# Kernel tuning notes

Hardware: AMD Instinct MI355X
Metric: run time of the kernel (lower is better)

Reference implementation:

```python
"""One inference step (DEPTH trunk layers) of a hybrid causal decoder with parallel head groups,
run for a prompt group and a sample group that share the same parameter arrays.

Layer: h = RMSNorm(x); z = h @ w_in (one combined projection, columns partitioned among mixers);
  A: width-4 causal depthwise conv + RG-LRU (Griffin), gated by gelu branch      -> W_A channels
  B: dilated sliding-window attention, patterns (128,1),(512,4),(2048,16), keys gathered by stride,
     patterns merged by softmax-denominator weighting, shared T5 relative bias      -> W_B channels
  C: multi-scale causal mean pooling (2,4,8,16) minus token, per-group linear, per-channel scale -> W_C
  D: gated linear attention (GLA), low-rank forget gate, per-head RMSNorm, swish output gate -> W_D
  x += RMSNorm(concat(A,B,C,D) @ w_out); x += RMSNorm(relu(RMSNorm(x) @ w_up)^2 @ w_down)

Inputs: x_prompt (BATCH, SEQ, D_MODEL), x_sample (DEC_BATCH, DEC_SEQ, D_MODEL),
  state_lru_h (DEPTH, DEC_BATCH, W_A), state_lru_conv (DEPTH, DEC_BATCH, CONV_W-1, W_A),
  cache_win_k, cache_win_v (DEPTH, DEC_BATCH, min(WIN_MAX, PAST_LEN), H_B, HD_B) oldest row first,
  state_pool (DEPTH, DEC_BATCH, POOL_HIST, W_C), state_gla (DEPTH, DEC_BATCH, H_D, DK_D, DV_D), weights.

Returns (y_prompt (BATCH, SEQ, D_MODEL), y_sample (DEC_BATCH, DEC_SEQ, D_MODEL),
  p_lru_h (DEPTH, BATCH, W_A), p_lru_conv (DEPTH, BATCH, CONV_W-1, W_A),
  p_win_k, p_win_v (DEPTH, BATCH, min(WIN_MAX, SEQ), H_B, HD_B), p_pool (DEPTH, BATCH, POOL_HIST, W_C),
  p_gla (DEPTH, BATCH, H_D, DK_D, DV_D),
  s_lru_h (DEPTH, DEC_BATCH, W_A), s_lru_conv (DEPTH, DEC_BATCH, CONV_W-1, W_A),
  s_win_k, s_win_v (DEPTH, DEC_BATCH, DEC_SEQ, H_B, HD_B) = new rows appended to the window buffer
  (oldest DEC_SEQ rows dropped), s_pool (DEPTH, DEC_BATCH, POOL_HIST, W_C),
  s_gla (DEPTH, DEC_BATCH, H_D, DK_D, DV_D)).
"""
import math
import jax
import jax.numpy as jnp
from jax import lax
import numpy as np

D_MODEL = 1024
BATCH = 1
SEQ = 16384
DEPTH = 2
DEC_BATCH = 32
DEC_SEQ = 1
PAST_LEN = 16384

MIX = D_MODEL
W_A = MIX // 4
H_A = 4
HB_A = W_A // H_A
CONV_W = 4
LRU_C = 8.0
W_B = MIX // 4
H_B = 4
HD_B = W_B // H_B
PATTERNS = ((128, 1), (512, 4), (2048, 16))
WIN_MAX = 2048
Q_BLOCK = 128
N_BUCKETS = 32
MAX_EXACT = 16
NEG_INF = -1e30
W_C = MIX // 4
POOL_WINDOWS = (2, 4, 8, 16)
G_C = W_C // len(POOL_WINDOWS)
POOL_HIST = 15
W_D = MIX - W_A - W_B - W_C
H_D = 4
DV_D = W_D // H_D
DK_D = DV_D // 2
GLA_RANK = 16
GLA_TAU = 16.0
GLA_CHUNK = 64
D_FF = 4 * D_MODEL
EPS = 1e-6
IN_SIZES = (W_A, W_A, W_B, W_B, W_B, W_C, H_D * DK_D, H_D * DK_D, W_D, W_D, GLA_RANK)
N_IN = sum(IN_SIZES)


def _split_points():
    pts, acc = [], 0
    for s in IN_SIZES[:-1]:
        acc += s
        pts.append(acc)
    return pts


def _dilated_offsets():
    return np.concatenate([np.arange(w // d + 1) * d for w, d in PATTERNS]).astype(np.int32)


def _t5_bucket(dist):
    n = np.maximum(dist, 1).astype(np.float32)
    large = MAX_EXACT + (np.log(n / MAX_EXACT) / np.log(WIN_MAX / MAX_EXACT)
                         * (N_BUCKETS - MAX_EXACT)).astype(np.int32)
    large = np.minimum(np.maximum(large, MAX_EXACT), N_BUCKETS - 1)
    return np.where(dist < MAX_EXACT, dist, large).astype(np.int32)


def rmsnorm(x, g):
    xf = x.astype(jnp.float32)
    y = xf * lax.rsqrt(jnp.mean(xf * xf, axis=-1, keepdims=True) + EPS)
    return (y * g.astype(jnp.float32)).astype(x.dtype)


def causal_conv(u_hist, u, w, b):
    T = u.shape[1]
    ext = jnp.concatenate([u_hist.astype(u.dtype), u], axis=1)
    out = b + w[0] * ext[:, 0:T]
    for j in range(1, CONV_W):
        out = out + w[j] * ext[:, j:j + T]
    return out, ext[:, -(CONV_W - 1):]


def rg_lru(u, h0, wa, ba, wx, bx, lam):
    B, T, _ = u.shape
    ub = u.reshape(B, T, H_A, HB_A)
    r = jax.nn.sigmoid(jnp.einsum('bthi,hij->bthj', ub, wa).reshape(B, T, W_A) + ba).astype(jnp.float32)
    gi = jax.nn.sigmoid(jnp.einsum('bthi,hij->bthj', ub, wx).reshape(B, T, W_A) + bx).astype(jnp.float32)
    log_a = -LRU_C * jax.nn.softplus(-lam.astype(jnp.float32)) * r
    a = jnp.exp(log_a)
    inp = jnp.sqrt(-jnp.expm1(2.0 * log_a)) * (gi * u.astype(jnp.float32))

    def step(h, ab):
        a_t, b_t = ab
        h = a_t * h + b_t
        return h, h

    h_last, hs = lax.scan(step, h0.astype(jnp.float32), (jnp.moveaxis(a, 1, 0), jnp.moveaxis(inp, 1, 0)))
    return jnp.moveaxis(hs, 0, 1), h_last


def dilated_attend(q, k_span, v_span, q_idx, q_pos, bias):
    dist = jnp.asarray(_dilated_offsets())
    idx = q_idx[:, None] - dist[None, :]
    valid = (q_pos[:, None] - dist[None, :] >= 0) & (idx >= 0)
    idx = jnp.clip(idx, 0, k_span.shape[1] - 1)
    kg = jnp.take(k_span, idx, axis=1)
    vg = jnp.take(v_span, idx, axis=1)
    logits = jnp.einsum('bqhd,bqkhd->bhqk', q, kg).astype(jnp.float32) * (HD_B ** -0.5)
    logits = logits + bias[None, :, None, :]
    logits = jnp.where(valid[None, None], logits, NEG_INF)
    probs = jax.nn.softmax(logits, axis=-1).astype(v_span.dtype)
    return jnp.einsum('bhqk,bqkhd->bqhd', probs, vg)


def dilated_attn_prompt(q, k, v, bias):
    B, T, H, hd = q.shape
    pad = jnp.zeros((B, WIN_MAX, H, hd), k.dtype)
    k_pad = jnp.concatenate([pad, k], axis=1)
    v_pad = jnp.concatenate([pad, v], axis=1)
    span = WIN_MAX + Q_BLOCK
    q_idx = WIN_MAX + jnp.arange(Q_BLOCK)

    def block(i):
        s = i * Q_BLOCK
        qb = lax.dynamic_slice_in_dim(q, s, Q_BLOCK, axis=1)
        kb = lax.dynamic_slice_in_dim(k_pad, s, span, axis=1)
        vb = lax.dynamic_slice_in_dim(v_pad, s, span, axis=1)
        return dilated_attend(qb, kb, vb, q_idx, s + jnp.arange(Q_BLOCK), bias)

    out = lax.map(block, jnp.arange(T // Q_BLOCK))
    return jnp.moveaxis(out, 0, 1).reshape(B, T, H, hd)


def dilated_attn_cached(q, k, v, k_buf, v_buf, pos0, bias):
    L = k_buf.shape[1]
    T = q.shape[1]
    k_all = jnp.concatenate([k_buf.astype(k.dtype), k], axis=1)
    v_all = jnp.concatenate([v_buf.astype(v.dtype), v], axis=1)
    return dilated_attend(q, k_all, v_all, L + jnp.arange(T), pos0 + jnp.arange(T), bias)


def pool_mix(u_hist, u, pos0, w_pool, scale):
    B, T, W = u.shape
    ext = jnp.concatenate([u_hist.astype(u.dtype), u], axis=1)
    c = jnp.cumsum(ext.astype(jnp.float32), axis=1)
    c = jnp.concatenate([jnp.zeros((B, 1, W), jnp.float32), c], axis=1)
    end = c[:, POOL_HIST + 1:]
    pos = (pos0 + jnp.arange(T)).astype(jnp.float32)
    means = []
    for g, w in enumerate(POOL_WINDOWS):
        sl = slice(g * G_C, (g + 1) * G_C)
        start = c[:, POOL_HIST + 1 - w:POOL_HIST + 1 - w + T, sl]
        cnt = jnp.minimum(float(w), pos + 1.0)[None, :, None]
        means.append((end[..., sl] - start) / cnt)
    pooled = jnp.concatenate(means, axis=-1) - u.astype(jnp.float32)
    y = jnp.einsum('btgc,gcd->btgd', pooled.reshape(B, T, len(POOL_WINDOWS), G_C),
                   w_pool.astype(jnp.float32)).reshape(B, T, W) * scale.astype(jnp.float32)
    return y.astype(u.dtype), ext[:, -POOL_HIST:]


def gla_recurrent(q, k, v, g, s0, chunk):
    B, T, H, DK = q.shape
    n = T // chunk

    def to_chunks(t):
        return jnp.moveaxis(t.reshape(B, n, chunk, H, t.shape[-1]), 1, 0)

    mask = jnp.tril(jnp.ones((chunk, chunk), dtype=bool))

    def step(S, inp):
        qc, kc, vc, gc = inp
        b = jnp.cumsum(gc, axis=1)
        qb = qc * jnp.exp(b)
        kb = kc * jnp.exp(-b)
        att = jnp.where(mask, jnp.einsum('bihd,bjhd->bhij', qb, kb), 0.0)
        o = jnp.einsum('bhij,bjhv->bihv', att, vc) + jnp.einsum('bihd,bhdv->bihv', qb, S)
        bl = b[:, -1]
        S = jnp.exp(bl)[..., None] * S + jnp.einsum('bjhd,bjhv->bhdv', kc * jnp.exp(bl[:, None] - b), vc)
        return S, o

    S, o = lax.scan(step, s0, (to_chunks(q), to_chunks(k), to_chunks(v), to_chunks(g)))
    return jnp.moveaxis(o, 0, 1).reshape(B, T, H, v.shape[-1]), S


def trunk_layer(x, pos0, lru_h0, conv_hist, pool_hist, gla_s0, attn_fn, p):
    B, T, _ = x.shape
    dt = x.dtype
    h = rmsnorm(x, p['norm_pre_mix'])
    z = h @ p['w_in']
    a_u, a_g, b_q, b_k, b_v, c_u, d_q, d_k, d_v, d_r, d_lr = jnp.split(z, _split_points(), axis=-1)

    u, conv_new = causal_conv(conv_hist, a_u, p['conv_w'], p['conv_b'])
    hs, h_new = rg_lru(u, lru_h0, p['lru_wa'], p['lru_ba'], p['lru_wx'], p['lru_bx'], p['lru_lambda'])
    y_a = (hs * jax.nn.gelu(a_g.astype(jnp.float32))).astype(dt)

    k_b = b_k.reshape(B, T, H_B, HD_B)
    v_b = b_v.reshape(B, T, H_B, HD_B)
    y_b = attn_fn(b_q.reshape(B, T, H_B, HD_B), k_b, v_b).reshape(B, T, W_B).astype(dt)

    y_c, pool_new = pool_mix(pool_hist, c_u, pos0, p['pool_w'], p['pool_scale'])

    qd = d_q.astype(jnp.float32).reshape(B, T, H_D, DK_D) * (DK_D ** -0.5)
    kd = d_k.astype(jnp.float32).reshape(B, T, H_D, DK_D)
    vd = d_v.astype(jnp.float32).reshape(B, T, H_D, DV_D)
    gd = (jax.nn.log_sigmoid((d_lr @ p['gla_w_lr'] + p['gla_b']).astype(jnp.float32)) / GLA_TAU)
    gd = gd.reshape(B, T, H_D, DK_D)
    od, s_new = gla_recurrent(qd, kd, vd, gd, gla_s0.astype(jnp.float32), math.gcd(T, GLA_CHUNK))
    od = od * lax.rsqrt(jnp.mean(od * od, axis=-1, keepdims=True) + EPS)
    y_d = (od.reshape(B, T, W_D) * p['gla_norm'].astype(jnp.float32)
           * jax.nn.silu(d_r.astype(jnp.float32))).astype(dt)

    mix = jnp.concatenate([y_a, y_b, y_c, y_d], axis=-1) @ p['w_out']
    x = x + rmsnorm(mix, p['norm_post_mix'])
    hm = rmsnorm(x, p['norm_pre_mlp'])
    m = jnp.square(jax.nn.relu(hm @ p['w_up'])) @ p['w_down']
    x = x + rmsnorm(m, p['norm_post_mlp'])
    return x, (h_new, conv_new, k_b, v_b, pool_new, s_new)


def setup_inputs(seed: int = 0) -> dict:
    key = jax.random.key(seed)
    ks = jax.random.split(key, 32)
    f32 = jnp.float32

    def nrm(k, shape, s):
        return s * jax.random.normal(k, shape, f32)

    L_s = min(WIN_MAX, PAST_LEN)
    a0 = jax.random.uniform(ks[30], (DEPTH, W_A), f32, 0.9, 0.999)
    sg = a0 ** (1.0 / LRU_C)
    lam = jnp.log(sg) - jnp.log1p(-sg)
    return {
        'x_prompt': nrm(ks[0], (BATCH, SEQ, D_MODEL), 1.0),
        'x_sample': nrm(ks[1], (DEC_BATCH, DEC_SEQ, D_MODEL), 1.0),
        'state_lru_h': nrm(ks[2], (DEPTH, DEC_BATCH, W_A), 0.5),
        'state_lru_conv': nrm(ks[3], (DEPTH, DEC_BATCH, CONV_W - 1, W_A), 1.0),
        'cache_win_k': nrm(ks[4], (DEPTH, DEC_BATCH, L_s, H_B, HD_B), 1.0),
        'cache_win_v': nrm(ks[5], (DEPTH, DEC_BATCH, L_s, H_B, HD_B), 1.0),
        'state_pool': nrm(ks[6], (DEPTH, DEC_BATCH, POOL_HIST, W_C), 1.0),
        'state_gla': nrm(ks[7], (DEPTH, DEC_BATCH, H_D, DK_D, DV_D), 0.5),
        'norm_pre_mix': 1.0 + nrm(ks[8], (DEPTH, D_MODEL), 0.02),
        'norm_post_mix': 1.0 + nrm(ks[9], (DEPTH, D_MODEL), 0.02),
        'norm_pre_mlp': 1.0 + nrm(ks[10], (DEPTH, D_MODEL), 0.02),
        'norm_post_mlp': 1.0 + nrm(ks[11], (DEPTH, D_MODEL), 0.02),
        'w_in': nrm(ks[12], (DEPTH, D_MODEL, N_IN), D_MODEL ** -0.5),
        'conv_w': nrm(ks[13], (DEPTH, CONV_W, W_A), CONV_W ** -0.5),
        'conv_b': nrm(ks[14], (DEPTH, W_A), 0.01),
        'lru_wa': nrm(ks[15], (DEPTH, H_A, HB_A, HB_A), HB_A ** -0.5),
        'lru_ba': nrm(ks[16], (DEPTH, W_A), 0.01),
        'lru_wx': nrm(ks[17], (DEPTH, H_A, HB_A, HB_A), HB_A ** -0.5),
        'lru_bx': nrm(ks[18], (DEPTH, W_A), 0.01),
        'lru_lambda': lam,
        'rel_bias': nrm(ks[19], (N_BUCKETS, H_B), 0.5),
        'pool_w': nrm(ks[20], (DEPTH, len(POOL_WINDOWS), G_C, G_C), G_C ** -0.5),
        'pool_scale': 1.0 + nrm(ks[21], (DEPTH, W_C), 0.02),
        'gla_w_lr': nrm(ks[22], (DEPTH, GLA_RANK, H_D * DK_D), GLA_RANK ** -0.5),
        'gla_b': nrm(ks[23], (DEPTH, H_D * DK_D), 0.01),
        'gla_norm': 1.0 + nrm(ks[24], (DEPTH, W_D), 0.02),
        'w_out': nrm(ks[25], (DEPTH, MIX, D_MODEL), MIX ** -0.5),
        'w_up': nrm(ks[26], (DEPTH, D_MODEL, D_FF), D_MODEL ** -0.5),
        'w_down': nrm(ks[27], (DEPTH, D_FF, D_MODEL), D_FF ** -0.5),
    }


def reference(x_prompt, x_sample, state_lru_h, state_lru_conv, cache_win_k, cache_win_v, state_pool,
              state_gla, norm_pre_mix, norm_post_mix, norm_pre_mlp, norm_post_mlp, w_in, conv_w, conv_b,
              lru_wa, lru_ba, lru_wx, lru_bx, lru_lambda, rel_bias, pool_w, pool_scale, gla_w_lr, gla_b,
              gla_norm, w_out, w_up, w_down):
    bucket = _t5_bucket(_dilated_offsets())
    bias = jnp.take(rel_bias.astype(jnp.float32), jnp.asarray(bucket), axis=0).T
    Bp, Tp = x_prompt.shape[0], x_prompt.shape[1]
    L_p = min(WIN_MAX, Tp)
    xp, xs = x_prompt, x_sample
    p_states, s_states = [], []
    for l in range(DEPTH):
        prm = {
            'norm_pre_mix': norm_pre_mix[l], 'norm_post_mix': norm_post_mix[l],
            'norm_pre_mlp': norm_pre_mlp[l], 'norm_post_mlp': norm_post_mlp[l],
            'w_in': w_in[l], 'conv_w': conv_w[l], 'conv_b': conv_b[l],
            'lru_wa': lru_wa[l], 'lru_ba': lru_ba[l], 'lru_wx': lru_wx[l], 'lru_bx': lru_bx[l],
            'lru_lambda': lru_lambda[l], 'pool_w': pool_w[l], 'pool_scale': pool_scale[l],
            'gla_w_lr': gla_w_lr[l], 'gla_b': gla_b[l], 'gla_norm': gla_norm[l],
            'w_out': w_out[l], 'w_up': w_up[l], 'w_down': w_down[l],
        }
        xp, (ph, pc, pk, pv, pp, pg) = trunk_layer(
            xp, 0,
            jnp.zeros((Bp, W_A), state_lru_h.dtype),
            jnp.zeros((Bp, CONV_W - 1, W_A), xp.dtype),
            jnp.zeros((Bp, POOL_HIST, W_C), xp.dtype),
            jnp.zeros((Bp, H_D, DK_D, DV_D), state_gla.dtype),
            lambda q, k, v: dilated_attn_prompt(q, k, v, bias), prm)
        p_states.append((ph.astype(state_lru_h.dtype), pc, pk[:, -L_p:], pv[:, -L_p:], pp,
                         pg.astype(state_gla.dtype)))
        kc, vc = cache_win_k[l], cache_win_v[l]
        xs, (sh, sc, sk, sv, sp, sgs) = trunk_layer(
            xs, PAST_LEN, state_lru_h[l], state_lru_conv[l], state_pool[l], state_gla[l],
            lambda q, k, v, kc=kc, vc=vc: dilated_attn_cached(q, k, v, kc, vc, PAST_LEN, bias), prm)
        s_states.append((sh.astype(state_lru_h.dtype), sc, sk, sv, sp, sgs.astype(state_gla.dtype)))
    p_h, p_conv, p_k, p_v, p_pool, p_gla = (jnp.stack(z, axis=0) for z in zip(*p_states))
    s_h, s_conv, s_k, s_v, s_pool, s_gla = (jnp.stack(z, axis=0) for z in zip(*s_states))
    return (xp, xs, p_h, p_conv, p_k, p_v, p_pool, p_gla, s_h, s_conv, s_k, s_v, s_pool, s_gla)
```

## Files before the change

kernel.hip:

```cpp
#include <hip/hip_runtime.h>
#include <hip/hip_cooperative_groups.h>
#include <cstdio>
#include <cstdint>
namespace cg = cooperative_groups;
namespace pg8 {
#define PG8_LAS __attribute__((address_space(3)))
typedef unsigned short bf16_t;
typedef short bf16x8 __attribute__((ext_vector_type(8)));
typedef float f32x4 __attribute__((ext_vector_type(4)));
typedef unsigned u32x4 __attribute__((ext_vector_type(4)));
constexpr int BM = 256, BK = 64, HALF = 128, HTB = HALF * BK * 2  , STAGE_BYTES = 8 * HTB, NXCD = 8, WGM = 8;

__host__ __device__ __forceinline__ int lds_byte(int r, int c) { const int st = (r >> 4) * 2 + (c >> 5), rr = r & 15, cc = c & 31, ob = rr * 64 + cc * 2; return st * 1024 + (ob ^ (((ob >> 9) & 1) << 5)); }
__host__ __device__ __forceinline__ void stage_rc(int b, int& R, int& C) { const int st = b / 1024, sb = b % 1024, swz = sb ^ (((sb >> 9) & 1) << 5); R = (st >> 1) * 16 + swz / 64; C = (st & 1) * 32 + (swz % 64) / 2; }
__host__ __device__ __forceinline__ int perm32(int rho) { const int n = rho >> 4, i = rho & 15; return 8 * (i >> 2) + 4 * n + (i & 3); }

struct Unit { int pm, pn; };
struct Gemm { const bf16_t* A; const bf16_t* Bt; int M, N, K; };

struct StaticOrder {
    int nM, nN, nwg, G, c;
    __host__ __device__ void init(int M, int N, int G_, int c_) { nM = M / BM; nN = N / BM; nwg = nM * nN; G = G_; c = c_; }
    __host__ __device__ bool next(int i, Unit& u) const {
        const long L = (long)i * G + c; if (L >= nwg) return false;
        int wgid = (int)L; { const int q = nwg / NXCD, r = nwg % NXCD, xcd = wgid % NXCD, off = wgid / NXCD; wgid = (xcd < r ? xcd * (q + 1) : r * (q + 1) + (xcd - r) * q) + off; }
        const int nig = WGM * nN, gid = wgid / nig, fm = gid * WGM, gsz = (nM - fm) < WGM ? (nM - fm) : WGM;
        u.pm = fm + ((wgid % nig) % gsz); u.pn = (wgid % nig) / gsz; return true;
    }
    __device__ __forceinline__ void a_ready(const Unit&) const {}
    __device__ __forceinline__ void done(const Unit&) const {}
};

__device__ __forceinline__ unsigned cvt_pk_bf16(float lo, float hi) { unsigned r; asm volatile("v_cvt_pk_bf16_f32 %0, %1, %2" : "=v"(r) : "v"(lo), "v"(hi)); return r; }
template <int ACT> struct EpiScaleBf16 {
    static constexpr bool PERM = true, AFTER_DRAIN = false;
    bf16_t* O; int ldc; const float* rscale;
    __device__ __forceinline__ void operator()(const f32x4 (&acc)[2][2][4][2], const Unit& u, int wr, int wc, int fr, int fq) const {
        const int row0 = u.pm * BM + wr * 64 + fr; const int col0 = u.pn * BM + wc * 32 + 8 * fq;
#pragma unroll
        for (int ai = 0; ai < 2; ++ai)
#pragma unroll
            for (int m = 0; m < 4; ++m) { const int row = row0 + ai * HALF + m * 16; const float sc = rscale[row]; bf16_t* rowp = O + (size_t)row * ldc + col0;
#pragma unroll
                for (int bj = 0; bj < 2; ++bj) { f32x4 v0 = acc[ai][bj][m][0] * sc, v1 = acc[ai][bj][m][1] * sc;
                    if (ACT == 1) {
#pragma unroll
                        for (int e = 0; e < 4; ++e) { const float a = fmaxf(v0[e], 0.f), b = fmaxf(v1[e], 0.f); v0[e] = a * a; v1[e] = b * b; } }
                    u32x4 w; w.x = cvt_pk_bf16(v0[0], v0[1]); w.y = cvt_pk_bf16(v0[2], v0[3]); w.z = cvt_pk_bf16(v1[0], v1[1]); w.w = cvt_pk_bf16(v1[2], v1[3]);
                    *(u32x4*)(rowp + bj * HALF) = w; } }
    }
};
struct EpiF32 {
    static constexpr bool PERM = true, AFTER_DRAIN = false;
    float* O; int ldc;
    __device__ __forceinline__ void operator()(const f32x4 (&acc)[2][2][4][2], const Unit& u, int wr, int wc, int fr, int fq) const {
        const int row0 = u.pm * BM + wr * 64 + fr; const int col0 = u.pn * BM + wc * 32 + 8 * fq;
#pragma unroll
        for (int ai = 0; ai < 2; ++ai)
#pragma unroll
            for (int m = 0; m < 4; ++m) { float* rowp = O + (size_t)(row0 + ai * HALF + m * 16) * ldc + col0;
#pragma unroll
                for (int bj = 0; bj < 2; ++bj) { *(f32x4*)(rowp + bj * HALF) = acc[ai][bj][m][0]; *(f32x4*)(rowp + bj * HALF + 4) = acc[ai][bj][m][1]; } }
    }
};

template <class Epi, class Sched, bool ALIGN_EPI = false, bool SP2 = false>
__device__ __forceinline__ void gemm_phase(PG8_LAS unsigned char* lds, const Gemm g, const Sched& S, const Epi& E) {
    int tid_l = threadIdx.x; asm volatile("" : "+v"(tid_l));
    const int tid = tid_l, wid = __builtin_amdgcn_readfirstlane(tid >> 6), lane = tid & 63, wr = wid >> 2, wc = wid & 3, fr = lane & 15, fq = lane >> 4;
    const int K = g.K, nt = K / BK;
    unsigned voffA, voffB;
    { int R, C; stage_rc(tid * 16, R, C); const int Rb = Epi::PERM ? ((R & ~31) + perm32(R & 31)) : R;
        voffA = (unsigned)(R * K + C) * 2u; voffB = (unsigned)(Rb * K + C) * 2u; }
    const size_t rstep = (size_t)64 * K * 2;
    const size_t kstep = (size_t)(BK * 2);
    const size_t hstep = (size_t)HALF * K * 2;
    const size_t tstep = 2 * hstep;
    const unsigned ldsw = (unsigned)wid * 1024u;
    const int aoff = lds_byte(wr * 64 + fr, fq * 8), boff = lds_byte(wc * 32 + fr, fq * 8);
#define PG8_SA(b, h) (((b) * 2 + (h)) * HTB)
#define PG8_SB(b, h) ((4 + (b) * 2 + (h)) * HTB)
#define PG8_STAGE(bufoff, gbase, voff) do { _Pragma("unroll") for (int _i = 0; _i < 2; ++_i) \
        __builtin_amdgcn_global_load_lds((const unsigned*)((const char*)(gbase) + (size_t)_i * rstep + (voff)), (PG8_LAS unsigned*)(lds + (bufoff) + ldsw + _i * 8192), 16, 0, 0); } while (0)
#define PG8_LDA(dst, b, h) do { _Pragma("unroll") for (int m = 0; m < 4; ++m) _Pragma("unroll") for (int k = 0; k < 2; ++k) dst[m][k] = *(const PG8_LAS bf16x8*)(lds + PG8_SA(b, h) + aoff + m * 2048 + k * 1024); } while (0)
#define PG8_LDB(dst, b, h) do { _Pragma("unroll") for (int n = 0; n < 2; ++n) _Pragma("unroll") for (int k = 0; k < 2; ++k) dst[n][k] = *(const PG8_LAS bf16x8*)(lds + PG8_SB(b, h) + boff + n * 2048 + k * 1024); } while (0)
#define PG8_MMA(ai, bj, At, Bt) do { __builtin_amdgcn_s_setprio(1); _Pragma("unroll") for (int m = 0; m < 4; ++m) _Pragma("unroll") for (int n = 0; n < 2; ++n) _Pragma("unroll") for (int k = 0; k < 2; ++k) \
        acc[ai][bj][m][n] = __builtin_amdgcn_mfma_f32_16x16x32_bf16(Bt[n][k], At[m][k], acc[ai][bj][m][n], 0, 0, 0); __builtin_amdgcn_s_setprio(0); } while (0)
#define PG8_WAIT_V(n) asm volatile("s_waitcnt vmcnt(" #n ")" ::: "memory")
#define PG8_WAIT_L(n) asm volatile("s_waitcnt lgkmcnt(" #n ")" ::: "memory")
#define PG8_BAR __builtin_amdgcn_s_barrier()
#define PG8_SCHED __builtin_amdgcn_sched_barrier(0)
    Unit cur, nxt; int ui = 0;
    if (!S.next(0, cur)) return;
    f32x4 acc[2][2][4][2];
#pragma unroll
    for (int a = 0; a < 2; ++a)
#pragma unroll
        for (int b = 0; b < 2; ++b)
#pragma unroll
            for (int m = 0; m < 4; ++m)
#pragma unroll
                for (int n = 0; n < 2; ++n) acc[a][b][m][n] = (f32x4){0.f, 0.f, 0.f, 0.f};
    bf16x8 At[4][2], B0[2][2], B1[2][2];
    const char* cA = (const char*)g.A + (size_t)cur.pm * tstep; const char* cB = (const char*)g.Bt + (size_t)cur.pn * tstep;
    S.a_ready(cur);
    if constexpr (SP2) {
        PG8_STAGE(PG8_SB(0, 0), cB, voffB); PG8_STAGE(PG8_SB(0, 1), cB + hstep, voffB); PG8_STAGE(PG8_SA(0, 0), cA, voffA); PG8_STAGE(PG8_SA(0, 1), cA + hstep, voffA);
        if (wr == 1) PG8_BAR;
        PG8_WAIT_V(2); PG8_BAR;
        PG8_STAGE(PG8_SB(1, 0), cB + kstep, voffB); PG8_STAGE(PG8_SA(1, 0), cA + kstep, voffA); PG8_STAGE(PG8_SB(1, 1), cB + hstep + kstep, voffB);
        PG8_WAIT_V(6); PG8_BAR;
    } else {
        PG8_STAGE(PG8_SB(0, 0), cB, voffB); PG8_STAGE(PG8_SA(0, 0), cA, voffA); PG8_STAGE(PG8_SB(0, 1), cB + hstep, voffB); PG8_STAGE(PG8_SA(0, 1), cA + hstep, voffA);
        if (wr == 1) PG8_BAR;
        PG8_WAIT_V(4); PG8_BAR;
        PG8_STAGE(PG8_SB(1, 0), cB + kstep, voffB); PG8_STAGE(PG8_SA(1, 0), cA + kstep, voffA); PG8_STAGE(PG8_SB(1, 1), cB + hstep + kstep, voffB);
        PG8_WAIT_V(6); PG8_BAR;
    }
    for (;;) {
        const bool has_next = S.next(ui + 1, nxt);
        const char* nA = has_next ? (const char*)g.A + (size_t)nxt.pm * tstep : cA; const char* nB = has_next ? (const char*)g.Bt + (size_t)nxt.pn * tstep : cB;
        for (int t = 0; t < nt; t += 2) {
            const bool last = (t == nt - 2);
            const char* a1 = cA + (size_t)(t + 1) * kstep;
            const char* a2 = last ? nA : cA + (size_t)(t + 2) * kstep; const char* b2 = last ? nB : cB + (size_t)(t + 2) * kstep;
            const char* a3 = a2 + kstep; const char* b3 = b2 + kstep;
            if (last && has_next) S.a_ready(nxt);
            if constexpr (SP2) {
            PG8_LDB(B0, 0, 0); PG8_LDB(B1, 0, 1); PG8_SCHED; PG8_LDA(At, 0, 0); PG8_STAGE(PG8_SA(1, 1), a1 + hstep, voffA);
            PG8_WAIT_V(8); PG8_WAIT_L(0); PG8_BAR; PG8_MMA(0, 0, At, B0); PG8_MMA(0, 1, At, B1); PG8_BAR; PG8_SCHED;
            PG8_LDA(At, 0, 1); PG8_STAGE(PG8_SB(0, 0), b2, voffB); PG8_STAGE(PG8_SB(0, 1), b2 + hstep, voffB); PG8_STAGE(PG8_SA(0, 0), a2, voffA);
            PG8_WAIT_V(8); PG8_WAIT_L(0); PG8_BAR; PG8_MMA(1, 0, At, B0); PG8_MMA(1, 1, At, B1); PG8_BAR; PG8_SCHED;
            PG8_LDB(B0, 1, 0); PG8_LDB(B1, 1, 1); PG8_SCHED; PG8_LDA(At, 1, 0); PG8_STAGE(PG8_SA(0, 1), a2 + hstep, voffA);
            PG8_WAIT_V(8); PG8_WAIT_L(0); PG8_BAR; PG8_MMA(0, 0, At, B0); PG8_MMA(0, 1, At, B1); PG8_BAR; PG8_SCHED;
            PG8_LDA(At, 1, 1); PG8_STAGE(PG8_SB(1, 0), b3, voffB); PG8_STAGE(PG8_SB(1, 1), b3 + hstep, voffB); PG8_STAGE(PG8_SA(1, 0), a3, voffA);
            PG8_WAIT_V(8); PG8_WAIT_L(0); PG8_BAR; PG8_MMA(1, 0, At, B0); PG8_MMA(1, 1, At, B1); PG8_BAR; PG8_SCHED;
            } else {
            PG8_LDB(B0, 0, 0); PG8_SCHED; PG8_LDA(At, 0, 0); PG8_STAGE(PG8_SA(1, 1), a1 + hstep, voffA);
            PG8_WAIT_L(8); PG8_BAR; PG8_WAIT_L(0); PG8_MMA(0, 0, At, B0); PG8_BAR; PG8_SCHED;
            PG8_LDB(B1, 0, 1); PG8_STAGE(PG8_SB(0, 0), b2, voffB);
            PG8_BAR; PG8_WAIT_L(0); PG8_MMA(0, 1, At, B1); PG8_BAR;
            PG8_LDA(At, 0, 1); PG8_STAGE(PG8_SA(0, 0), a2, voffA);
            PG8_BAR; PG8_WAIT_L(0); PG8_MMA(1, 0, At, B0); PG8_BAR; PG8_SCHED;
            PG8_STAGE(PG8_SB(0, 1), b2 + hstep, voffB);
            PG8_WAIT_V(6); PG8_BAR; PG8_MMA(1, 1, At, B1); PG8_BAR;
            PG8_LDB(B0, 1, 0); PG8_SCHED; PG8_LDA(At, 1, 0); PG8_STAGE(PG8_SA(0, 1), a2 + hstep, voffA);
            PG8_WAIT_L(8); PG8_BAR; PG8_WAIT_L(0); PG8_MMA(0, 0, At, B0); PG8_BAR; PG8_SCHED;
            PG8_LDB(B1, 1, 1); PG8_STAGE(PG8_SB(1, 0), b3, voffB);
            PG8_BAR; PG8_WAIT_L(0); PG8_MMA(0, 1, At, B1); PG8_BAR;
            PG8_LDA(At, 1, 1); PG8_STAGE(PG8_SA(1, 0), a3, voffA);
            PG8_BAR; PG8_WAIT_L(0); PG8_MMA(1, 0, At, B0); PG8_BAR; PG8_SCHED;
            PG8_STAGE(PG8_SB(1, 1), b3 + hstep, voffB);
            PG8_WAIT_V(6); PG8_BAR; PG8_MMA(1, 1, At, B1); PG8_BAR;
            }
        }
        if constexpr (ALIGN_EPI) { if (wr == 0) PG8_BAR; }
        if constexpr (!Epi::AFTER_DRAIN) { E(acc, cur, wr, wc, fr, fq); S.done(cur); }
        if (!has_next) break;
#pragma unroll
        for (int a = 0; a < 2; ++a)
#pragma unroll
            for (int b = 0; b < 2; ++b)
#pragma unroll
                for (int m = 0; m < 4; ++m)
#pragma unroll
                    for (int n = 0; n < 2; ++n) acc[a][b][m][n] = (f32x4){0.f, 0.f, 0.f, 0.f};
        cur = nxt; cA = nA; cB = nB; ++ui;
        if constexpr (ALIGN_EPI) { if (wr == 1) PG8_BAR; }
    }
    PG8_WAIT_V(0);
    if constexpr (!ALIGN_EPI) { if (wr == 0) PG8_BAR; }
    PG8_BAR;
    if constexpr (Epi::AFTER_DRAIN) { E.fused(acc, cur, wr, wc, fr, fq, lds, wid, lane); S.done(cur); }
#undef PG8_SA
#undef PG8_SB
#undef PG8_STAGE
#undef PG8_LDA
#undef PG8_LDB
#undef PG8_MMA
#undef PG8_WAIT_V
#undef PG8_WAIT_L
#undef PG8_BAR
#undef PG8_SCHED
}
}

#define GAS __attribute__((address_space(1)))
#define LAS __attribute__((address_space(3)))
typedef unsigned short bf16_t;
typedef float f32x4 __attribute__((ext_vector_type(4)));
typedef unsigned u32x4 __attribute__((ext_vector_type(4)));
typedef unsigned u32x2 __attribute__((ext_vector_type(2)));

constexpr int NT = 512, NWAVES = 8;
constexpr int DM = 1024, TP = 16384, NB = 32, MROWS = 16640, NROWS = TP + NB, NZ = 2304, NIN = 2320, FF = 4096;
constexpr float EPS = 1e-6f;
constexpr int C_AU = 0, C_AG = 256, C_BQ = 512, C_BK = 768, C_BV = 1024, C_CU = 1280, C_DQ = 1536, C_DK = 1664, C_DV = 1792, C_DR = 2048;
enum { I_XP = 0, I_XS, I_SLH, I_SLC, I_CK, I_CV, I_SPOOL, I_SGLA, I_NPREMIX, I_NPOSTMIX, I_NPREMLP, I_NPOSTMLP, I_WIN, I_CONVW, I_CONVB, I_WA, I_BA, I_WX, I_BX, I_LAM, I_RELB, I_POOLW, I_POOLS, I_WLR, I_GLAB, I_GLAN, I_WOUT, I_WUP, I_WDOWN, N_INPUTS };
constexpr size_t O_YP = 0, O_YS = O_YP + (size_t)TP * DM, O_PH = O_YS + NB * DM, O_PC = O_PH + 2 * 256, O_PK = O_PC + 2 * 3 * 256, O_PV = O_PK + 2 * 2048 * 256,
                 O_PP = O_PV + 2 * 2048 * 256, O_PG = O_PP + 2 * 15 * 256, O_SH = O_PG + 2 * 8192, O_SC = O_SH + 2 * NB * 256, O_SK = O_SC + 2 * NB * 3 * 256,
                 O_SV = O_SK + 2 * NB * 256, O_SP = O_SV + 2 * NB * 256, O_SG = O_SP + 2 * NB * 15 * 256, O_END = O_SG + 2 * NB * 8192;
static_assert(O_END == 19801600, "output size");
constexpr size_t MiB = 1u << 20;
constexpr size_t WS_CTL = 0, CTL_ZERO_BYTES = 1 * MiB;
constexpr size_t WS_WIN = 2 * MiB, WS_WOUT = 11 * MiB, WS_WUP = 15 * MiB, WS_WDN = 31 * MiB;
constexpr size_t WS_XB = 47 * MiB, WS_Z = 80 * MiB, WS_Y = 154 * MiB, WS_MIX = 187 * MiB, WS_U = 252 * MiB;
constexpr size_t WS_RSTD = 382 * MiB, WS_DLR = 383 * MiB, WS_HLOC = 385 * MiB, WS_PCUM = 401 * MiB, WS_LAGG = 417 * MiB;
constexpr size_t WS_GDS = 419 * MiB, WS_GDEC = 427 * MiB, WS_GB = 428 * MiB, WS_BIAS = 436 * MiB, WS_PART = 437 * MiB, WS_VT = 438 * MiB, WS_END = 463 * MiB;
constexpr int CW_BAR = 4096;
constexpr int LDS_BYTES = 147456, MISC_OFF = 131072 + 320;

__constant__ unsigned char BUCKET[387] = {
0,1,2,3,4,5,6,7,8,9,10,11,12,13,14,15,16,16,16,16,16,16,17,17,17,17,17,17,17,17,18,18,18,18,18,18,18,18,18,18,19,19,19,19,19,19,19,19,19,19,19,19,19,19,20,20,20,20,20,20,20,20,20,20,20,20,20,20,20,20,20,20,20,21,21,21,21,21,21,21,21,21,21,21,21,21,21,21,21,21,21,21,21,21,21,21,21,21,21,22,22,22,22,22,22,22,22,22,22,22,22,22,22,22,22,22,22,22,22,22,22,22,22,22,22,22,22,22,22,
0,4,8,12,16,16,17,17,18,18,19,19,19,19,20,20,20,20,20,21,21,21,21,21,21,22,22,22,22,22,22,22,22,22,23,23,23,23,23,23,23,23,23,23,23,23,24,24,24,24,24,24,24,24,24,24,24,24,24,24,24,24,25,25,25,25,25,25,25,25,25,25,25,25,25,25,25,25,25,25,25,25,25,26,26,26,26,26,26,26,26,26,26,26,26,26,26,26,26,26,26,26,26,26,26,26,26,26,26,26,26,26,26,27,27,27,27,27,27,27,27,27,27,27,27,27,27,27,27,
0,16,18,19,20,21,21,22,22,23,23,23,24,24,24,24,25,25,25,25,25,26,26,26,26,26,26,26,26,27,27,27,27,27,27,27,27,27,27,28,28,28,28,28,28,28,28,28,28,28,28,28,29,29,29,29,29,29,29,29,29,29,29,29,29,29,29,29,29,29,30,30,30,30,30,30,30,30,30,30,30,30,30,30,30,30,30,30,30,30,30,30,30,30,30,31,31,31,31,31,31,31,31,31,31,31,31,31,31,31,31,31,31,31,31,31,31,31,31,31,31,31,31,31,31,31,31,31,31};

#define XB_TMO      128
#define XB_XCNT(j)  (256  + 64 * (j))
#define XB_XSUB(j)  (1280 + 64 * (j))
#define XB_XGEN(j)  (2304 + 64 * (j))
#define XB_TOP      3328
#define XB_TOPGEN   3392
#define XCD_BAR_WORDS 3456
#define XB_SPIN_CAP (1u << 18)
__device__ __forceinline__ unsigned xb_ld(unsigned* p)              { return __hip_atomic_load(p, __ATOMIC_RELAXED, __HIP_MEMORY_SCOPE_AGENT); }
__device__ __forceinline__ unsigned xb_add(unsigned* p, unsigned v) { return __hip_atomic_fetch_add(p, v, __ATOMIC_RELAXED, __HIP_MEMORY_SCOPE_AGENT); }
__device__ __forceinline__ unsigned xb_xcc_id() { return (unsigned)__builtin_amdgcn_s_getreg((3 << 11) | 20) & 0xFu; }
#define XB_SPIN(cond, bar) do { unsigned _sp = 0; while (cond) { __builtin_amdgcn_s_sleep(1); \
    if ((++_sp & 255u) == 0u) { if (xb_ld(&(bar)[XB_TMO])) break; if (_sp > XB_SPIN_CAP) { atomicAdd(&(bar)[XB_TMO], 1u); break; } } } } while (0)
struct XcdBarrier { unsigned* bar; unsigned x; volatile LAS unsigned* st; };
__device__ __forceinline__ XcdBarrier xcd_barrier_post(unsigned* bar, volatile LAS unsigned* st) {
    XcdBarrier b; b.bar = bar; b.x = xb_xcc_id(); b.st = st;
    if (threadIdx.x == 0) (void)xb_add(&bar[XB_XCNT(b.x)], 1u);
    return b;
}
__device__ __forceinline__ void xcd_barrier_complete(unsigned* bar, unsigned x, unsigned& nloc, unsigned& nx) {
    const unsigned G = gridDim.x * gridDim.y * gridDim.z;
    unsigned sum, cnt, mine, sp = 0u;
    for (;;) {
        sum = 0u; cnt = 0u; mine = 0u;
#pragma unroll
        for (unsigned j = 0; j < 16; ++j) { const unsigned c = xb_ld(&bar[XB_XCNT(j)]); sum += c; cnt += (c > 0u) ? 1u : 0u; mine = (j == x) ? c : mine; }
        if (sum == G) break;
        __builtin_amdgcn_s_sleep(1);
        if ((++sp & 255u) == 0u) { if (xb_ld(&bar[XB_TMO])) break; if (sp > XB_SPIN_CAP) { atomicAdd(&bar[XB_TMO], 1u); break; } }
    }
    nloc = mine > 0u ? mine : 1u; nx = cnt > 0u ? cnt : 1u;
}
__device__ __forceinline__ void xcd_barrier(const XcdBarrier& b) {
    asm volatile("s_waitcnt vmcnt(0)" ::: "memory");
    __syncthreads();
    if (threadIdx.x == 0) {
        unsigned* bar = b.bar;
        __builtin_amdgcn_s_waitcnt(0);
        unsigned nloc = b.st[0], nx = b.st[1];
        if (nloc == 0u) { xcd_barrier_complete(bar, b.x, nloc, nx); b.st[0] = nloc; b.st[1] = nx; }
        const unsigned old = xb_add(&bar[XB_XSUB(b.x)], 1u);
        const unsigned gen = old / nloc;
        if (old + 1u == (gen + 1u) * nloc) {
            __builtin_amdgcn_fence(__ATOMIC_RELEASE, "agent");
            asm volatile("s_waitcnt vmcnt(0)" ::: "memory");
            const unsigned og = xb_add(&bar[XB_TOP], 1u);
            const unsigned tg = og / nx;
            if (og + 1u == (tg + 1u) * nx) xb_add(&bar[XB_TOPGEN], 1u);
            else XB_SPIN(xb_ld(&bar[XB_TOPGEN]) == tg, bar);
            __builtin_amdgcn_fence(__ATOMIC_ACQUIRE, "agent");
            xb_add(&bar[XB_XGEN(b.x)], 1u);
            asm volatile("s_waitcnt vmcnt(0)" ::: "memory");
        } else {
            XB_SPIN(xb_ld(&bar[XB_XGEN(b.x)]) == gen, bar);
            __builtin_amdgcn_fence(__ATOMIC_ACQUIRE, "agent");
            asm volatile("s_waitcnt vmcnt(0)" ::: "memory");
        }
    }
    __syncthreads();
}

#define LDS_WAIT() asm volatile("s_waitcnt lgkmcnt(0)" ::: "memory")
__device__ __forceinline__ float bf2f(bf16_t b) { return __uint_as_float((unsigned)b << 16); }
__device__ __forceinline__ float bflo(unsigned w) { return __uint_as_float(w << 16); }
__device__ __forceinline__ float bfhi(unsigned w) { return __uint_as_float(w & 0xffff0000u); }
__device__ __forceinline__ unsigned f2bf(float f) { unsigned u = __float_as_uint(f); return (u + 0x7fffu + ((u >> 16) & 1u)) >> 16; }
__device__ __forceinline__ unsigned pk2(float lo, float hi) { return f2bf(lo) | (f2bf(hi) << 16); }
__device__ __forceinline__ float wave_sum(float v) {
#pragma unroll
    for (int o = 1; o < 64; o <<= 1) v += __shfl_xor(v, o);
    return v;
}
__device__ __forceinline__ float wave_max(float v) {
#pragma unroll
    for (int o = 1; o < 64; o <<= 1) v = fmaxf(v, __shfl_xor(v, o));
    return v;
}
__device__ __forceinline__ float sigmoidf_(float x) { return 1.0f / (1.0f + __expf(-x)); }
__device__ __forceinline__ float logsigmoidf_(float x) { return fminf(x, 0.f) - log1pf(__expf(-fabsf(x))); }
__device__ __forceinline__ float gelu_tanh(float x) { const float u = 0.7978845608028654f * (x + 0.044715f * x * x * x); return 0.5f * x * (1.0f + tanhf(u)); }
__device__ __forceinline__ float siluf_(float x) { return x / (1.0f + __expf(-x)); }

struct Args { const float* in[N_INPUTS]; float* out; unsigned char* ws; };

__device__ __forceinline__ void p0_transpose_item(const float* W, int ldw, int K, int Ncols, const float* kscale, bf16_t* WT, LAS float* scr, int item, int lane) {
    const int nblk = Ncols / 32, kb = item / nblk, nb = item % nblk, k0 = 64 * kb, n0 = 32 * nb;
#pragma unroll 8
    for (int i = 0; i < 32; ++i) { const int kk = 2 * i + (lane >> 5); const float s = kscale ? kscale[k0 + kk] : 1.0f; scr[kk * 33 + (lane & 31)] = W[(size_t)(k0 + kk) * ldw + n0 + (lane & 31)] * s; }
    LDS_WAIT(); asm volatile("" ::: "memory");
    const int c = lane & 7;
#pragma unroll
    for (int j = 0; j < 4; ++j) { const int n = (lane >> 3) + 8 * j; const LAS float* s = scr + (8 * c) * 33 + n;
        u32x4 o; o.x = pk2(s[0 * 33], s[1 * 33]); o.y = pk2(s[2 * 33], s[3 * 33]); o.z = pk2(s[4 * 33], s[5 * 33]); o.w = pk2(s[6 * 33], s[7 * 33]);
        *(u32x4*)(WT + (size_t)(n0 + n) * K + k0 + 8 * c) = o; }
    LDS_WAIT(); asm volatile("" ::: "memory");
}

template <bool HAS_MIX, bool WANT_DLR>
__device__ __forceinline__ void rowpass(LAS unsigned char* lds, const float* xsrcP, const float* xsrcS, float* xdst, const float* mix, const float* gpost,
                                        const float* gpre_next, const float* win_next, bf16_t* XB, float* RSTD, float* DLR, int gw, int NGW, int tid) {
    const int lane = tid & 63;
    LAS float* WLT = (LAS float*)lds;
    if (WANT_DLR) {
        for (int idx = tid; idx < 16384; idx += NT) { const int k = idx >> 4, j = idx & 15; WLT[j * 1028 + k] = gpre_next[k] * win_next[(size_t)k * NIN + NZ + j]; }
        __syncthreads();
    }
    for (int row = gw; row < NROWS; row += NGW) {
        const float* xs = (row < TP) ? xsrcP + (size_t)row * DM : xsrcS + (size_t)(row - TP) * DM;
        f32x4 v[4];
#pragma unroll
        for (int j = 0; j < 4; ++j) v[j] = *(const f32x4*)(xs + 4 * lane + 256 * j);
        if (HAS_MIX) {
            f32x4 mv[4]; float s = 0.f;
#pragma unroll
            for (int j = 0; j < 4; ++j) { mv[j] = *(const f32x4*)(mix + (size_t)row * DM + 4 * lane + 256 * j); s += (mv[j].x * mv[j].x + mv[j].y * mv[j].y) + (mv[j].z * mv[j].z + mv[j].w * mv[j].w); }
            const float rm = rsqrtf(wave_sum(s) * (1.0f / DM) + EPS);
#pragma unroll
            for (int j = 0; j < 4; ++j) { const f32x4 g = *(const f32x4*)(gpost + 4 * lane + 256 * j); v[j] = v[j] + mv[j] * rm * g; }
        }
        if (xdst) {
#pragma unroll
            for (int j = 0; j < 4; ++j) *(f32x4*)(xdst + (size_t)row * DM + 4 * lane + 256 * j) = v[j];
        }
        float s2 = 0.f;
#pragma unroll
        for (int j = 0; j < 4; ++j) s2 += (v[j].x * v[j].x + v[j].y * v[j].y) + (v[j].z * v[j].z + v[j].w * v[j].w);
        const float rstd = rsqrtf(wave_sum(s2) * (1.0f / DM) + EPS);
        if (lane == 0) RSTD[row] = rstd;
#pragma unroll
        for (int j = 0; j < 4; ++j) { u32x2 w; w.x = pk2(v[j].x, v[j].y); w.y = pk2(v[j].z, v[j].w); *(u32x2*)(XB + (size_t)row * DM + 4 * lane + 256 * j) = w; }
        if (WANT_DLR) {
            float mine = 0.f; int lo = 4 * lane; asm volatile("" : "+v"(lo));
#pragma unroll
            for (int jj = 0; jj < 16; ++jj) {
                float a = 0.f;
#pragma unroll
                for (int j = 0; j < 4; ++j) { const f32x4 w = *(const LAS f32x4*)(WLT + jj * 1028 + lo + 256 * j); a += (v[j].x * w.x + v[j].y * w.y) + (v[j].z * w.z + v[j].w * w.w); }
                a = wave_sum(a);
                if ((lo >> 2) == jj) mine = a;
            }
            if (lane < 16) DLR[(size_t)row * 16 + lane] = mine * rstd;
        }
    }
    if (WANT_DLR) __syncthreads();
}

struct LayerP {
    const float *conv_w, *conv_b, *wa, *ba, *wx, *bx, *lam, *pool_w, *pool_s, *w_lr, *gla_b, *gla_n;
    const float *slh, *slc, *ck, *cv, *spool, *sgla;
    int l;
};
struct WsP { bf16_t *XB, *Z, *Y, *U; float *MIX, *RSTD, *DLR, *HLOC, *PCUM, *LA, *LH, *HIN, *GDS, *GDEC, *GB, *BIAS; };

constexpr int XS = 68;

__device__ __forceinline__ void lru_local(LAS unsigned char* lds, int tile, const LayerP& L, const WsP& W, float* out, int tid) {
    asm volatile("" : "+v"(tid));
    LAS float* XT = (LAS float*)lds;
    const int ch = tid & 255, half = tid >> 8, h = ch >> 6, j = ch & 63;
    const int t0 = tile * 64 + half * 32;
    const bf16_t* zc = W.Z + C_AU + ch;
    const float w0 = L.conv_w[ch], w1 = L.conv_w[256 + ch], w2 = L.conv_w[512 + ch], w3 = L.conv_w[768 + ch], cb = L.conv_b[ch];
    float am3 = (t0 >= 3) ? bf2f(zc[(size_t)(t0 - 3) * NZ]) : 0.f, am2 = (t0 >= 3) ? bf2f(zc[(size_t)(t0 - 2) * NZ]) : 0.f, am1 = (t0 >= 3) ? bf2f(zc[(size_t)(t0 - 1) * NZ]) : 0.f;
    float u[32];
#pragma unroll
    for (int tok = 0; tok < 32; ++tok) { const float a0 = bf2f(zc[(size_t)(t0 + tok) * NZ]); u[tok] = cb + w0 * am3 + w1 * am2 + w2 * am1 + w3 * a0; am3 = am2; am2 = am1; am1 = a0;
        XT[ch * XS + half * 32 + tok] = u[tok]; }
    if (tile == 255 && half == 1) { float* o = out + O_PC + (size_t)L.l * 768 + ch; o[0] = am3; o[256] = am2; o[512] = am1; }
    __syncthreads();
    float r[32], gi[32];
#pragma unroll
    for (int tok = 0; tok < 32; ++tok) { r[tok] = 0.f; gi[tok] = 0.f; }
    const float* wa = L.wa + h * 4096 + j; const float* wx = L.wx + h * 4096 + j;
    for (int i = 0; i < 64; ++i) {
        const float a_ = wa[i * 64], x_ = wx[i * 64];
        const LAS f32x4* xr = (const LAS f32x4*)(XT + (h * 64 + i) * XS + half * 32);
#pragma unroll
        for (int q = 0; q < 8; ++q) { const f32x4 xv = xr[q];
#pragma unroll
            for (int e = 0; e < 4; ++e) { r[4 * q + e] += xv[e] * a_; gi[4 * q + e] += xv[e] * x_; } }
    }
    const float ba = L.ba[ch], bx = L.bx[ch], c8 = -8.0f * log1pf(__expf(-L.lam[ch]));
    float P = 1.f, hl = 0.f;
#pragma unroll
    for (int tok = 0; tok < 32; ++tok) {
        const float rr = sigmoidf_(r[tok] + ba), gg = sigmoidf_(gi[tok] + bx), la = c8 * rr, a = __expf(la);
        const float inp = sqrtf(-expm1f(2.0f * la)) * (gg * u[tok]);
        hl = a * hl + inp; P *= a;
        W.HLOC[(size_t)(t0 + tok) * 256 + ch] = hl; W.PCUM[(size_t)(t0 + tok) * 256 + ch] = P;
    }
    const int seg = tile * 2 + half;
    W.LA[seg * 256 + ch] = P; W.LH[seg * 256 + ch] = hl;
    __syncthreads();
}

__device__ __forceinline__ void gla_local(LAS unsigned char* lds, int c, const LayerP& L, const WsP& W, int tid) {
    asm volatile("" : "+v"(tid));
    LAS float* Bc = (LAS float*)lds;
    LAS float* Kd = Bc + 8192;
    LAS float* Vs = Kd + 8192;
    const int t0 = c * 64;
    {
        const int n = tid & 127, q = tid >> 7;
        float wl[16];
#pragma unroll
        for (int jj = 0; jj < 16; ++jj) wl[jj] = L.w_lr[jj * 128 + n];
        const float gb = L.gla_b[n];
        for (int tt = 0; tt < 16; ++tt) { const int tok = q * 16 + tt; const float* d = W.DLR + (size_t)(t0 + tok) * 16; float a = gb;
#pragma unroll
            for (int jj = 0; jj < 16; ++jj) a += d[jj] * wl[jj];
            Bc[tok * 128 + n] = logsigmoidf_(a) * (1.0f / 16.0f); }
    }
    __syncthreads();
    if (tid < 128) { float s = 0.f; for (int tok = 0; tok < 64; ++tok) { s += Bc[tok * 128 + tid]; Bc[tok * 128 + tid] = s; W.GB[(size_t)(t0 + tok) * 128 + tid] = s; } }
    for (int idx = tid; idx < 64 * 16; idx += NT) { const int tok = idx >> 4, c8 = idx & 15; const u32x4 v = *(const u32x4*)(W.Z + (size_t)(t0 + tok) * NZ + C_DK + c8 * 8); LAS float* o = Kd + tok * 128 + c8 * 8;
        o[0] = bflo(v.x); o[1] = bfhi(v.x); o[2] = bflo(v.y); o[3] = bfhi(v.y); o[4] = bflo(v.z); o[5] = bfhi(v.z); o[6] = bflo(v.w); o[7] = bfhi(v.w); }
    for (int idx = tid; idx < 64 * 32; idx += NT) { const int tok = idx >> 5, c8 = idx & 31; const u32x4 v = *(const u32x4*)(W.Z + (size_t)(t0 + tok) * NZ + C_DV + c8 * 8); LAS float* o = Vs + tok * 256 + c8 * 8;
        o[0] = bflo(v.x); o[1] = bfhi(v.x); o[2] = bflo(v.y); o[3] = bfhi(v.y); o[4] = bflo(v.z); o[5] = bfhi(v.z); o[6] = bflo(v.w); o[7] = bfhi(v.w); }
    __syncthreads();
    for (int idx = tid; idx < 8192; idx += NT) { const int n = idx & 127; Kd[idx] *= __expf(Bc[63 * 128 + n] - Bc[idx]); }
    __syncthreads();
    {
        const int h = tid >> 7, dk = (tid & 127) >> 2, dv0 = (tid & 3) * 16;
        float acc[16];
#pragma unroll
        for (int e = 0; e < 16; ++e) acc[e] = 0.f;
        for (int jt = 0; jt < 64; ++jt) { const float kd = Kd[jt * 128 + h * 32 + dk]; const LAS f32x4* vp = (const LAS f32x4*)(Vs + jt * 256 + h * 64 + dv0);
#pragma unroll
            for (int q = 0; q < 4; ++q) { const f32x4 vv = vp[q];
#pragma unroll
                for (int e = 0; e < 4; ++e) acc[4 * q + e] += kd * vv[e]; } }
        float* o = W.GDS + ((size_t)(c * 4 + h) * 32 + dk) * 64 + dv0;
#pragma unroll
        for (int q = 0; q < 4; ++q) *(f32x4*)(o + 4 * q) = (f32x4){acc[4 * q], acc[4 * q + 1], acc[4 * q + 2], acc[4 * q + 3]};
        if ((tid & 3) == 0) W.GDEC[c * 128 + h * 32 + dk] = __expf(Bc[63 * 128 + h * 32 + dk]);
    }
    __syncthreads();
}

__device__ __forceinline__ void pool_tile(LAS unsigned char* lds, int tile, const LayerP& L, const WsP& W, float* out, int tid) {
    asm volatile("" : "+v"(tid));
    LAS float* PT = (LAS float*)lds;
    LAS bf16_t* CU = (LAS bf16_t*)(lds + 256 * XS * 4);
    const int t0 = tile * 64;
    for (int idx = tid; idx < 79 * 32; idx += NT) { const int r = idx >> 5, c8 = idx & 31; const int t = t0 - 15 + r;
        u32x4 v = (u32x4){0u, 0u, 0u, 0u}; if (t >= 0) v = *(const u32x4*)(W.Z + (size_t)t * NZ + C_CU + c8 * 8);
        *(LAS u32x4*)(CU + r * 256 + c8 * 8) = v; }
    __syncthreads();
    const int ch = tid & 255, half = tid >> 8, g = ch >> 6, w = 2 << g;
    if (tile == 255) { for (int r = 64 + half; r < 79; r += 2) out[O_PP + (size_t)L.l * 3840 + (r - 64) * 256 + ch] = bf2f(CU[r * 256 + ch]); }
    for (int tok = 0; tok < 32; ++tok) { const int tl = half * 32 + tok, t = t0 + tl; float s = 0.f;
        for (int i = 0; i < w; ++i) s += bf2f(CU[(15 + tl - i) * 256 + ch]);
        const float cnt = (float)((t + 1 < w) ? (t + 1) : w);
        PT[ch * XS + tl] = s / cnt - bf2f(CU[(15 + tl) * 256 + ch]); }
    __syncthreads();
    float acc[32];
#pragma unroll
    for (int tok = 0; tok < 32; ++tok) acc[tok] = 0.f;
    const float* wp = L.pool_w + g * 4096 + (ch & 63);
    for (int i = 0; i < 64; ++i) { const float w_ = wp[i * 64]; const LAS f32x4* xr = (const LAS f32x4*)(PT + (g * 64 + i) * XS + half * 32);
#pragma unroll
        for (int q = 0; q < 8; ++q) { const f32x4 xv = xr[q];
#pragma unroll
            for (int e = 0; e < 4; ++e) acc[4 * q + e] += xv[e] * w_; } }
    const float sc = L.pool_s[ch];
#pragma unroll
    for (int tok = 0; tok < 32; ++tok) W.Y[(size_t)(t0 + half * 32 + tok) * DM + 512 + ch] = (bf16_t)f2bf(acc[tok] * sc);
    __syncthreads();
}

__device__ __forceinline__ void unpack8(const u32x4 v, float* d) { d[0] = bflo(v.x); d[1] = bfhi(v.x); d[2] = bflo(v.y); d[3] = bfhi(v.y); d[4] = bflo(v.z); d[5] = bfhi(v.z); d[6] = bflo(v.w); d[7] = bfhi(v.w); }

typedef short bf16x8s __attribute__((ext_vector_type(8)));
constexpr int VT_LDS_STRIDE = 258;
__device__ __forceinline__ void vt_repack(LAS unsigned char* lds, int tile, const WsP& W, bf16_t* VT, int tid) {
    asm volatile("" : "+v"(tid));
    LAS bf16_t* VL = (LAS bf16_t*)lds;
    const int t0 = tile * 64;
    for (int idx = tid; idx < 64 * 128; idx += NT) { const int tok = idx >> 7, c2 = idx & 127;
        *(LAS unsigned*)(VL + tok * VT_LDS_STRIDE + 2 * c2) = *(const unsigned*)(W.Z + (size_t)(t0 + tok) * NZ + C_BV + 2 * c2); }
    __syncthreads();
#pragma unroll 4
    for (int k = 0; k < 24; ++k) {
        const int idx = tid + NT * k, p = idx >> 12, rem = idx & 4095, c = rem & 255, gq = rem >> 8;
        const int d = 1 << (2 * p);
        const int tb = (p == 0) ? 4 * gq : ((p == 1) ? (gq & 3) + 16 * (gq >> 2) : gq);
        const int di = (p == 0) ? t0 + 4 * gq : ((p == 1) ? (gq & 3) * (TP / 4) + t0 / 4 + 4 * (gq >> 2) : gq * (TP / 16) + t0 / 16);
        const unsigned e0 = VL[(tb) * VT_LDS_STRIDE + c], e1 = VL[(tb + d) * VT_LDS_STRIDE + c], e2 = VL[(tb + 2 * d) * VT_LDS_STRIDE + c], e3 = VL[(tb + 3 * d) * VT_LDS_STRIDE + c];
        u32x2 w; w.x = e0 | (e1 << 16); w.y = e2 | (e3 << 16);
        *(u32x2*)(VT + ((size_t)(p * 256 + c)) * TP + di) = w;
    }
    __syncthreads();
}
struct AttnFrag { bf16x8s k[2][2]; u32x2 v[4][2]; };
template <int P>
__device__ __forceinline__ AttnFrag attn_load(const bf16_t* Zk, const bf16_t* VTp, int ub0, int r, int pr, int q, int g) {
    constexpr int d = 1 << (2 * P);
    AttnFrag f;
#pragma unroll
    for (int tl = 0; tl < 2; ++tl) {
        const int kb = 2 * pr + tl;
        int pos = r + d * (ub0 + 16 * kb + q); pos = pos < 0 ? 0 : (pos > TP - 1 ? TP - 1 : pos);
        const bf16_t* kp = Zk + (size_t)pos * NZ;
        f.k[tl][0] = *(const bf16x8s*)(kp); f.k[tl][1] = *(const bf16x8s*)(kp + 32);
        int u4 = ub0 + 16 * kb + 4 * g; u4 = u4 < 0 ? 0 : (u4 > TP / d - 4 ? TP / d - 4 : u4);
        const bf16_t* vp = VTp + r * (TP / d) + u4;
#pragma unroll
        for (int nb = 0; nb < 4; ++nb) f.v[nb][tl] = *(const u32x2*)(vp + (size_t)nb * 16 * TP);
    }
    return f;
}
template <int P>
__device__ __forceinline__ void attn_compute(const AttnFrag& f, const bf16x8s (&qf)[2], const LAS float* BLp, int jb, int jmax, int pr, f32x4 (&oacc)[4], float& m, float& l) {
    f32x4 sA = (f32x4){0.f, 0.f, 0.f, 0.f}, sB = (f32x4){0.f, 0.f, 0.f, 0.f};
    sA = __builtin_amdgcn_mfma_f32_16x16x32_bf16(f.k[0][0], qf[0], sA, 0, 0, 0); sA = __builtin_amdgcn_mfma_f32_16x16x32_bf16(f.k[0][1], qf[1], sA, 0, 0, 0);
    sB = __builtin_amdgcn_mfma_f32_16x16x32_bf16(f.k[1][0], qf[0], sB, 0, 0, 0); sB = __builtin_amdgcn_mfma_f32_16x16x32_bf16(f.k[1][1], qf[1], sB, 0, 0, 0);
    const int jA0 = jb - 32 * pr;
    bool vA[4], vB[4]; float mx = -1.0e30f;
#pragma unroll
    for (int e = 0; e < 4; ++e) {
        const int jA = jA0 - e, jB = jA0 - 16 - e;
        vA[e] = (unsigned)jA <= (unsigned)jmax; vB[e] = (unsigned)jB <= (unsigned)jmax;
        sA[e] = vA[e] ? sA[e] * 0.125f + BLp[jA] : -1.0e30f; sB[e] = vB[e] ? sB[e] * 0.125f + BLp[jB] : -1.0e30f;
        mx = fmaxf(mx, fmaxf(sA[e], sB[e]));
    }
    mx = fmaxf(mx, __shfl_xor(mx, 16)); mx = fmaxf(mx, __shfl_xor(mx, 32));
    const float mn = fmaxf(m, mx), alpha = __expf(m - mn);
    m = mn;
    float pA[4], pB[4], rs = 0.f;
#pragma unroll
    for (int e = 0; e < 4; ++e) { pA[e] = vA[e] ? __expf(sA[e] - mn) : 0.f; pB[e] = vB[e] ? __expf(sB[e] - mn) : 0.f; rs += pA[e] + pB[e]; }
    l = l * alpha + rs;
    union { bf16x8s v; unsigned u[4]; } pf;
    pf.u[0] = pk2(pA[0], pA[1]); pf.u[1] = pk2(pA[2], pA[3]); pf.u[2] = pk2(pB[0], pB[1]); pf.u[3] = pk2(pB[2], pB[3]);
#pragma unroll
    for (int nb = 0; nb < 4; ++nb) {
        union { bf16x8s v; unsigned u[4]; } vf; vf.u[0] = f.v[nb][0].x; vf.u[1] = f.v[nb][0].y; vf.u[2] = f.v[nb][1].x; vf.u[3] = f.v[nb][1].y;
        oacc[nb] = oacc[nb] * alpha;
        oacc[nb] = __builtin_amdgcn_mfma_f32_16x16x32_bf16(vf.v, pf.v, oacc[nb], 0, 0, 0);
    }
}
template <int P>
__device__ __forceinline__ void attn_pattern(const WsP& W, const bf16_t* VT, const LAS float* BL, int h, int t0, int rho, int q, int g, const bf16x8s (&qf)[2], f32x4 (&oacc)[4], float& m, float& l) {
    constexpr int d = 1 << (2 * P), a = 16 >> (2 * P), NP = (P == 0) ? 12 : ((P == 1) ? 6 : 5);
    const int r = rho & (d - 1), uq0 = (t0 + rho) >> (2 * P), ub0 = (uq0 - 128) & ~15, off = uq0 - 128 - ub0;
    const int uqi = uq0 + a * q, jmax = uqi < 128 ? uqi : 128, jb = a * q + off + 128 - 4 * g;
    const bf16_t* Zk = W.Z + C_BK + h * 64 + 8 * g;
    const bf16_t* VTp = VT + ((size_t)(P * 256 + h * 64 + q)) * TP;
    const LAS float* BLp = BL + P * 640 + 256;
    AttnFrag cur = attn_load<P>(Zk, VTp, ub0, r, 0, q, g);
#pragma unroll 1
    for (int pr = 0; pr < NP; ++pr) {
        const AttnFrag nxt = attn_load<P>(Zk, VTp, ub0, r, (pr + 1 < NP) ? pr + 1 : pr, q, g);
        attn_compute<P>(cur, qf, BLp, jb, jmax, pr, oacc, m, l);
        cur = nxt;
    }
}
__device__ __forceinline__ void attn_mfma_item(const LAS float* BL, const WsP& W, const bf16_t* VT, int h, int tb, int rho, int lane) {
    asm volatile("" : "+v"(lane));
    const int q = lane & 15, g = lane >> 4, t0 = tb * 256, tq = t0 + rho + 16 * q;
    bf16x8s qf[2];
    { const bf16_t* qp = W.Z + (size_t)tq * NZ + C_BQ + h * 64 + 8 * g; qf[0] = *(const bf16x8s*)qp; qf[1] = *(const bf16x8s*)(qp + 32); }
    f32x4 oacc[4];
#pragma unroll
    for (int nb = 0; nb < 4; ++nb) oacc[nb] = (f32x4){0.f, 0.f, 0.f, 0.f};
    float m = -1.0e30f, l = 0.f;
    attn_pattern<0>(W, VT, BL, h, t0, rho, q, g, qf, oacc, m, l);
    attn_pattern<1>(W, VT, BL, h, t0, rho, q, g, qf, oacc, m, l);
    attn_pattern<2>(W, VT, BL, h, t0, rho, q, g, qf, oacc, m, l);
    l += __shfl_xor(l, 16); l += __shfl_xor(l, 32);
    const float inv = 1.0f / l;
    bf16_t* yp = W.Y + (size_t)tq * DM + 256 + h * 64 + 4 * g;
#pragma unroll
    for (int nb = 0; nb < 4; ++nb) { u32x2 w; w.x = pk2(oacc[nb][0] * inv, oacc[nb][1] * inv); w.y = pk2(oacc[nb][2] * inv, oacc[nb][3] * inv); *(u32x2*)(yp + 16 * nb) = w; }
}
__device__ __forceinline__ void attn_sample_part(const LayerP& L, const WsP& W, float* PART, int si, int lane) {
    asm volatile("" : "+v"(lane));
    const int chunk = si & 7, bh = si >> 3, b = bh >> 2, h = bh & 3, sg = lane >> 4, dg = lane & 15;
    const size_t zrow = (size_t)(TP + b) * NZ;
    float q[4];
    { const u32x2 w = *(const u32x2*)(W.Z + zrow + C_BQ + h * 64 + dg * 4); q[0] = bflo(w.x); q[1] = bfhi(w.x); q[2] = bflo(w.y); q[3] = bfhi(w.y); }
    const float* ckb = L.ck + (size_t)b * 2048 * 256 + h * 64 + dg * 4; const float* cvb = L.cv + (size_t)b * 2048 * 256 + h * 64 + dg * 4;
    float lg[13]; float m = -3.0e38f;
#pragma unroll
    for (int i = 0; i < 13; ++i) {
        const int sl = i * 4 + sg, s = chunk * 49 + sl; const bool valid = (sl < 49) && (s < 387);
        const int p = (s >= 258) ? 2 : ((s >= 129) ? 1 : 0); const int jj = s - 129 * p; const int idx = 2048 - (jj << (2 * p));
        float d = 0.f;
        if (valid) {
            f32x4 kk;
            if (idx == 2048) { const u32x2 w = *(const u32x2*)(W.Z + zrow + C_BK + h * 64 + dg * 4); kk = (f32x4){bflo(w.x), bfhi(w.x), bflo(w.y), bfhi(w.y)}; }
            else kk = *(const f32x4*)(ckb + (size_t)idx * 256);
            d = (q[0] * kk.x + q[1] * kk.y) + (q[2] * kk.z + q[3] * kk.w);
        }
        d += __shfl_xor(d, 1); d += __shfl_xor(d, 2); d += __shfl_xor(d, 4); d += __shfl_xor(d, 8);
        lg[i] = valid ? d * 0.125f + W.BIAS[h * 388 + (valid ? s : 0)] : -1.0e30f;
        m = fmaxf(m, lg[i]);
    }
    m = fmaxf(m, __shfl_xor(m, 16)); m = fmaxf(m, __shfl_xor(m, 32));
    float o[4] = {0.f, 0.f, 0.f, 0.f}; float sum = 0.f;
#pragma unroll
    for (int i = 0; i < 13; ++i) {
        const int sl = i * 4 + sg, s = chunk * 49 + sl; const bool valid = (sl < 49) && (s < 387);
        const int p = (s >= 258) ? 2 : ((s >= 129) ? 1 : 0); const int jj = s - 129 * p; const int idx = 2048 - (jj << (2 * p));
        if (valid) {
            const float pr = __expf(lg[i] - m); sum += pr;
            f32x4 vv;
            if (idx == 2048) { const u32x2 w = *(const u32x2*)(W.Z + zrow + C_BV + h * 64 + dg * 4); vv = (f32x4){bflo(w.x), bfhi(w.x), bflo(w.y), bfhi(w.y)}; }
            else vv = *(const f32x4*)(cvb + (size_t)idx * 256);
            o[0] += pr * vv.x; o[1] += pr * vv.y; o[2] += pr * vv.z; o[3] += pr * vv.w;
        }
    }
    sum += __shfl_xor(sum, 16); sum += __shfl_xor(sum, 32);
#pragma unroll
    for (int e = 0; e < 4; ++e) { o[e] += __shfl_xor(o[e], 16); o[e] += __shfl_xor(o[e], 32); }
    float* pp = PART + (size_t)si * 72;
    if (sg == 0) *(f32x4*)(pp + dg * 4) = (f32x4){o[0], o[1], o[2], o[3]};
    if (lane == 0) { pp[64] = m; pp[65] = sum; }
}
__device__ __forceinline__ void attn_sample_combine(const WsP& W, const float* PART, int bh, int lane) {
    asm volatile("" : "+v"(lane));
    const float* pp = PART + (size_t)bh * 8 * 72;
    float mc[8], M = -3.0e38f;
#pragma unroll
    for (int c = 0; c < 8; ++c) { mc[c] = pp[c * 72 + 64]; M = fmaxf(M, mc[c]); }
    float S = 0.f, o = 0.f;
#pragma unroll
    for (int c = 0; c < 8; ++c) { const float f = __expf(mc[c] - M); S += pp[c * 72 + 65] * f; o += pp[c * 72 + lane] * f; }
    const int b = bh >> 2, h = bh & 3;
    W.Y[(size_t)(TP + b) * DM + 256 + h * 64 + lane] = (bf16_t)f2bf(o / S);
}

__device__ __forceinline__ void sample_mixers(LAS unsigned char* lds, int b, const LayerP& L, const WsP& W, float* out, int tid) {
    asm volatile("" : "+v"(tid));
    LAS float* US = (LAS float*)lds;
    LAS float* PS = US + 256;
    LAS float* EG = PS + 256;
    LAS float* QS = EG + 128;
    LAS float* KS = QS + 128;
    LAS float* VV = KS + 128;
    LAS float* OP = VV + 256;
    const int row = TP + b, lb = b;
    const bf16_t* zr = W.Z + (size_t)row * NZ;
    const int l = L.l;
    if (tid < 256) {
        const int ch = tid;
        const float h0 = L.slc[((size_t)lb * 3 + 0) * 256 + ch], h1 = L.slc[((size_t)lb * 3 + 1) * 256 + ch], h2 = L.slc[((size_t)lb * 3 + 2) * 256 + ch], a0 = bf2f(zr[C_AU + ch]);
        US[ch] = L.conv_b[ch] + L.conv_w[ch] * h0 + L.conv_w[256 + ch] * h1 + L.conv_w[512 + ch] * h2 + L.conv_w[768 + ch] * a0;
        float* o = out + O_SC + ((size_t)(l * NB + b) * 3) * 256 + ch; o[0] = h1; o[256] = h2; o[512] = a0;
        out[O_SK + (size_t)(l * NB + b) * 256 + ch] = bf2f(zr[C_BK + ch]);
        out[O_SV + (size_t)(l * NB + b) * 256 + ch] = bf2f(zr[C_BV + ch]);
    } else {
        const int ch = tid - 256, g = ch >> 6, w = 2 << g;
        const float* hp = L.spool + (size_t)lb * 15 * 256 + ch; const float cu = bf2f(zr[C_CU + ch]);
        float s = cu;
#pragma unroll 1
        for (int i = 1; i < w; ++i) s += hp[(15 - i) * 256];
        PS[ch] = s / (float)w - cu;
        float* o = out + O_SP + (size_t)(l * NB + b) * 15 * 256 + ch;
#pragma unroll 2
        for (int r = 0; r < 14; ++r) o[r * 256] = hp[(r + 1) * 256];
        o[14 * 256] = cu;
    }
    if (tid < 128) {
        const int n = tid; float a = L.gla_b[n]; const float* d = W.DLR + (size_t)row * 16;
#pragma unroll
        for (int jj = 0; jj < 16; ++jj) a += d[jj] * L.w_lr[jj * 128 + n];
        EG[n] = __expf(logsigmoidf_(a) * (1.0f / 16.0f)); QS[n] = bf2f(zr[C_DQ + n]) * 0.17677669529663687f; KS[n] = bf2f(zr[C_DK + n]);
    } else if (tid < 384) { VV[tid - 128] = bf2f(zr[C_DV + tid - 128]); }
    __syncthreads();
    if (tid < 256) {
        const int ch = tid, h = ch >> 6, j = ch & 63; float r = 0.f, gi = 0.f;
#pragma unroll 16
        for (int i = 0; i < 64; ++i) { const float uu = US[h * 64 + i]; r += uu * L.wa[h * 4096 + i * 64 + j]; gi += uu * L.wx[h * 4096 + i * 64 + j]; }
        const float rr = sigmoidf_(r + L.ba[ch]), gg = sigmoidf_(gi + L.bx[ch]), la = -8.0f * log1pf(__expf(-L.lam[ch])) * rr, a = __expf(la);
        const float hn = a * L.slh[(size_t)lb * 256 + ch] + sqrtf(-expm1f(2.0f * la)) * (gg * US[ch]);
        out[O_SH + (size_t)(l * NB + b) * 256 + ch] = hn;
        W.Y[(size_t)row * DM + ch] = (bf16_t)f2bf(hn * gelu_tanh(bf2f(zr[C_AG + ch])));
    } else {
        const int d = tid - 256, g = d >> 6; float a = 0.f;
#pragma unroll 16
        for (int c = 0; c < 64; ++c) a += PS[g * 64 + c] * L.pool_w[g * 4096 + c * 64 + (d & 63)];
        W.Y[(size_t)row * DM + 512 + d] = (bf16_t)f2bf(a * L.pool_s[d]);
    }
    {
        const int dv = tid & 63, wv = tid >> 6;
        float po[4] = {0.f, 0.f, 0.f, 0.f};
#pragma unroll
        for (int k = 0; k < 16; ++k) { const int idx = tid + NT * k, hh = idx >> 11, dk = (idx >> 6) & 31;
            const float s0 = L.sgla[(size_t)lb * 8192 + idx]; const float sn = EG[hh * 32 + dk] * s0 + KS[hh * 32 + dk] * VV[hh * 64 + dv];
            out[O_SG + (size_t)(l * NB + b) * 8192 + idx] = sn; po[k >> 2] += QS[hh * 32 + dk] * sn; }
#pragma unroll
        for (int hh = 0; hh < 4; ++hh) OP[wv * 256 + hh * 64 + dv] = po[hh];
    }
    __syncthreads();
    if (tid < 256) {
        float o = 0.f;
#pragma unroll
        for (int wv = 0; wv < 8; ++wv) o += OP[wv * 256 + tid];
        const float ss = wave_sum(o * o);
        const float y = o * rsqrtf(ss * (1.0f / 64.0f) + EPS) * L.gla_n[tid] * siluf_(bf2f(zr[C_DR + tid]));
        W.Y[(size_t)row * DM + 768 + tid] = (bf16_t)f2bf(y);
    }
    __syncthreads();
}

__device__ __forceinline__ void gla_scan_item(LAS unsigned char* lds, int it, const LayerP& L, const WsP& W, float* out, int tid) {
    asm volatile("" : "+v"(tid));
    LAS float* SA = (LAS float*)lds; LAS float* SS = SA + 16;
    const int h = it >> 6, dk = (it >> 1) & 31, dv0 = (it & 1) * 32, cgp = tid >> 5, e = tid & 31;
    float d[16], s[16];
#pragma unroll
    for (int i = 0; i < 16; ++i) { const int c = cgp * 16 + i; d[i] = W.GDEC[c * 128 + h * 32 + dk]; s[i] = W.GDS[((size_t)(c * 4 + h) * 32 + dk) * 64 + dv0 + e]; }
    float A = 1.f, S = 0.f;
#pragma unroll
    for (int i = 0; i < 16; ++i) { S = d[i] * S + s[i]; A *= d[i]; }
    if (e == 0) SA[cgp] = A;
    SS[cgp * 32 + e] = S;
    __syncthreads();
    float Sin = 0.f;
    for (int jg = 0; jg < cgp; ++jg) Sin = SA[jg] * Sin + SS[jg * 32 + e];
    S = Sin;
#pragma unroll
    for (int i = 0; i < 16; ++i) { const int c = cgp * 16 + i; W.GDS[((size_t)(c * 4 + h) * 32 + dk) * 64 + dv0 + e] = S; S = d[i] * S + s[i]; }
    if (cgp == 15) out[O_PG + (size_t)L.l * 8192 + (h * 32 + dk) * 64 + dv0 + e] = S;
    __syncthreads();
}
__device__ __forceinline__ void lru_scan_item(LAS unsigned char* lds, int it, const LayerP& L, const WsP& W, float* out, int tid) {
    asm volatile("" : "+v"(tid));
    LAS float* LA_ = (LAS float*)lds; LAS float* LH_ = LA_ + 512;
    const int e = tid & 15, sg = tid >> 4, ch = it * 16 + e;
    float a[16], hh[16];
#pragma unroll
    for (int i = 0; i < 16; ++i) { const int seg = sg * 16 + i; a[i] = W.LA[seg * 256 + ch]; hh[i] = W.LH[seg * 256 + ch]; }
    float A = 1.f, H = 0.f;
#pragma unroll
    for (int i = 0; i < 16; ++i) { H = a[i] * H + hh[i]; A *= a[i]; }
    LA_[sg * 16 + e] = A; LH_[sg * 16 + e] = H;
    __syncthreads();
    float Hin = 0.f;
    for (int jg = 0; jg < sg; ++jg) Hin = LA_[jg * 16 + e] * Hin + LH_[jg * 16 + e];
    H = Hin;
#pragma unroll
    for (int i = 0; i < 16; ++i) { const int seg = sg * 16 + i; W.HIN[seg * 256 + ch] = H; H = a[i] * H + hh[i]; }
    if (sg == 31) out[O_PH + (size_t)L.l * 256 + ch] = H;
    __syncthreads();
}

__device__ __forceinline__ void lru_final(int tile, const LayerP& L, const WsP& W, int tid) {
    asm volatile("" : "+v"(tid));
    const int ch = tid & 255, half = tid >> 8, seg = tile * 2 + half, t0 = tile * 64 + half * 32;
    const float hin = W.HIN[seg * 256 + ch];
#pragma unroll 4
    for (int tok = 0; tok < 32; ++tok) { const size_t t = (size_t)(t0 + tok);
        const float hv = W.HLOC[t * 256 + ch] + W.PCUM[t * 256 + ch] * hin;
        W.Y[t * DM + ch] = (bf16_t)f2bf(hv * gelu_tanh(bf2f(W.Z[t * NZ + C_AG + ch]))); }
}
__device__ __forceinline__ void gla_final(LAS unsigned char* lds, int c, const LayerP& L, const WsP& W, int tid) {
    asm volatile("" : "+v"(tid));
    LAS float* QB = (LAS float*)lds;
    LAS float* KB = QB + 64 * 33;
    LAS float* VS = KB + 64 * 33;
    LAS float* SS = VS + 4096;
    LAS float* ATT = SS + 2048;
    const int t0 = c * 64, lane = tid & 63, wv = tid >> 6;
    for (int h = 0; h < 4; ++h) {
        for (int idx = tid; idx < 2048; idx += NT) { const int tok = idx >> 5, d = idx & 31; const size_t t = (size_t)(t0 + tok);
            const float bb = W.GB[t * 128 + h * 32 + d];
            QB[tok * 33 + d] = bf2f(W.Z[t * NZ + C_DQ + h * 32 + d]) * 0.17677669529663687f * __expf(bb);
            KB[tok * 33 + d] = bf2f(W.Z[t * NZ + C_DK + h * 32 + d]) * __expf(-bb);
            SS[idx] = W.GDS[((size_t)(c * 4 + h) * 32) * 64 + idx]; }
        for (int idx = tid; idx < 4096; idx += NT) { const int tok = idx >> 6, v = idx & 63; VS[idx] = bf2f(W.Z[(size_t)(t0 + tok) * NZ + C_DV + h * 64 + v]); }
        __syncthreads();
#pragma unroll
        for (int k = 0; k < 8; ++k) { const int i = wv + 8 * k, jt = lane; float a = 0.f;
            if (jt <= i) {
#pragma unroll
                for (int d = 0; d < 32; ++d) a += QB[i * 33 + d] * KB[jt * 33 + d]; }
            ATT[i * 65 + jt] = a; }
        __syncthreads();
#pragma unroll
        for (int k = 0; k < 8; ++k) { const int i = wv + 8 * k, v = lane; float o = 0.f;
            for (int jt = 0; jt <= i; ++jt) o += ATT[i * 65 + jt] * VS[jt * 64 + v];
#pragma unroll
            for (int d = 0; d < 32; ++d) o += QB[i * 33 + d] * SS[d * 64 + v];
            const float ss = wave_sum(o * o); const size_t t = (size_t)(t0 + i);
            const float y = o * rsqrtf(ss * (1.0f / 64.0f) + EPS) * L.gla_n[h * 64 + v] * siluf_(bf2f(W.Z[t * NZ + C_DR + h * 64 + v]));
            W.Y[t * DM + 768 + h * 64 + v] = (bf16_t)f2bf(y); }
        __syncthreads();
    }
}

typedef float f32x16 __attribute__((ext_vector_type(16)));
template <int MODE, int K>
__device__ __forceinline__ void skinny_unit(LAS unsigned char* lds, const bf16_t* A, const bf16_t* Bt, int n0, void* O, int ldo, const float* rscale, int tid) {
    asm volatile("" : "+v"(tid));
    const int lane = tid & 63, wave = tid >> 6, r = lane & 31, hh = lane >> 5;
    constexpr int KW = K / 8, STEPS = KW / 16;
    const bf16_t* ap = A + (size_t)(TP + r) * K + wave * KW + 8 * hh;
    const bf16_t* bp = Bt + (size_t)(n0 + r) * K + wave * KW + 8 * hh;
    f32x16 acc;
#pragma unroll
    for (int e = 0; e < 16; ++e) acc[e] = 0.f;
#pragma unroll 8
    for (int st = 0; st < STEPS; ++st) { const bf16x8s a = *(const bf16x8s*)(ap + st * 16); const bf16x8s b = *(const bf16x8s*)(bp + st * 16); acc = __builtin_amdgcn_mfma_f32_32x32x16_bf16(a, b, acc, 0, 0, 0); }
    LAS float* RED = (LAS float*)lds;
#pragma unroll
    for (int e = 0; e < 16; ++e) RED[(wave * 16 + e) * 64 + lane] = acc[e];
    __syncthreads();
#pragma unroll
    for (int k = 0; k < 2; ++k) { const int reg = wave * 2 + k; float v = 0.f;
#pragma unroll
        for (int w = 0; w < 8; ++w) v += RED[(w * 16 + reg) * 64 + lane];
        const int row = TP + (reg & 3) + 8 * (reg >> 2) + 4 * hh, col = n0 + r;
        if (MODE == 2) ((float*)O)[(size_t)row * ldo + col] = v;
        else { float x = v * rscale[row]; if (MODE == 1) { x = fmaxf(x, 0.f); x = x * x; } ((bf16_t*)O)[(size_t)row * ldo + col] = (bf16_t)f2bf(x); } }
    __syncthreads();
}

constexpr int PT_OFF = 131072 + 1024;
typedef volatile LAS unsigned long long* PtrTab;
__device__ __forceinline__ unsigned long long pt_ld(PtrTab PT, int i) { const unsigned long long v = PT[i]; const unsigned lo = __builtin_amdgcn_readfirstlane((unsigned)v), hi = __builtin_amdgcn_readfirstlane((unsigned)(v >> 32)); return ((unsigned long long)hi << 32) | lo; }
#define IN_(i) ((const float*)pt_ld(PT, (i)))
#define FRESH_IDS() int tid = threadIdx.x; asm volatile("" : "+v"(tid)); const int lane = tid & 63; const int wave = __builtin_amdgcn_readfirstlane(tid >> 6); const int gw = bid * NWAVES + wave, NGW = G * NWAVES; (void)lane; (void)gw; (void)NGW; \
    unsigned char* ws = (unsigned char*)pt_ld(PT, 30); float* out = (float*)pt_ld(PT, 29); (void)out
__device__ __forceinline__ WsP make_w(unsigned char* ws) {
    WsP W;
    W.XB = (bf16_t*)(ws + WS_XB); W.Z = (bf16_t*)(ws + WS_Z); W.Y = (bf16_t*)(ws + WS_Y); W.U = (bf16_t*)(ws + WS_U); W.MIX = (float*)(ws + WS_MIX);
    W.RSTD = (float*)(ws + WS_RSTD); W.DLR = (float*)(ws + WS_DLR); W.HLOC = (float*)(ws + WS_HLOC); W.PCUM = (float*)(ws + WS_PCUM);
    W.LA = (float*)(ws + WS_LAGG); W.LH = W.LA + 512 * 256; W.HIN = W.LH + 512 * 256;
    W.GDS = (float*)(ws + WS_GDS); W.GDEC = (float*)(ws + WS_GDEC); W.GB = (float*)(ws + WS_GB); W.BIAS = (float*)(ws + WS_BIAS);
    return W;
}
__device__ __forceinline__ LayerP make_l(PtrTab PT, int l) {
    LayerP L;
    L.l = l;
    L.conv_w = IN_(I_CONVW) + l * 1024; L.conv_b = IN_(I_CONVB) + l * 256; L.wa = IN_(I_WA) + l * 16384; L.ba = IN_(I_BA) + l * 256;
    L.wx = IN_(I_WX) + l * 16384; L.bx = IN_(I_BX) + l * 256; L.lam = IN_(I_LAM) + l * 256; L.pool_w = IN_(I_POOLW) + l * 16384; L.pool_s = IN_(I_POOLS) + l * 256;
    L.w_lr = IN_(I_WLR) + l * 2048; L.gla_b = IN_(I_GLAB) + l * 128; L.gla_n = IN_(I_GLAN) + l * 256;
    L.slh = IN_(I_SLH) + (size_t)l * NB * 256; L.slc = IN_(I_SLC) + (size_t)l * NB * 768; L.ck = IN_(I_CK) + (size_t)l * NB * 2048 * 256; L.cv = IN_(I_CV) + (size_t)l * NB * 2048 * 256;
    L.spool = IN_(I_SPOOL) + (size_t)l * NB * 3840; L.sgla = IN_(I_SGLA) + (size_t)l * NB * 8192;
    return L;
}

__global__ void __launch_bounds__(NT, 2) mk_fwd(Args args) {
    extern __shared__ __attribute__((aligned(16))) unsigned char lds_raw[];
    LAS unsigned char* lds = (LAS unsigned char*)lds_raw;
    cg::grid_group grid = cg::this_grid();
    const int G = gridDim.x, bid = blockIdx.x;
    volatile LAS unsigned* MISC = (volatile LAS unsigned*)(lds + MISC_OFF);
    PtrTab PT = (PtrTab)(lds + PT_OFF);
    if (threadIdx.x < 32) MISC[threadIdx.x] = 0u;
    if (threadIdx.x == 64) {
        PT[0] = (unsigned long long)args.in[0]; PT[1] = (unsigned long long)args.in[1]; PT[2] = (unsigned long long)args.in[2]; PT[3] = (unsigned long long)args.in[3];
        PT[4] = (unsigned long long)args.in[4]; PT[5] = (unsigned long long)args.in[5]; PT[6] = (unsigned long long)args.in[6]; PT[7] = (unsigned long long)args.in[7];
        PT[8] = (unsigned long long)args.in[8]; PT[9] = (unsigned long long)args.in[9]; PT[10] = (unsigned long long)args.in[10]; PT[11] = (unsigned long long)args.in[11];
        PT[12] = (unsigned long long)args.in[12]; PT[13] = (unsigned long long)args.in[13]; PT[14] = (unsigned long long)args.in[14]; PT[15] = (unsigned long long)args.in[15];
        PT[16] = (unsigned long long)args.in[16]; PT[17] = (unsigned long long)args.in[17]; PT[18] = (unsigned long long)args.in[18]; PT[19] = (unsigned long long)args.in[19];
        PT[20] = (unsigned long long)args.in[20]; PT[21] = (unsigned long long)args.in[21]; PT[22] = (unsigned long long)args.in[22]; PT[23] = (unsigned long long)args.in[23];
        PT[24] = (unsigned long long)args.in[24]; PT[25] = (unsigned long long)args.in[25]; PT[26] = (unsigned long long)args.in[26]; PT[27] = (unsigned long long)args.in[27];
        PT[28] = (unsigned long long)args.in[28]; PT[29] = (unsigned long long)args.out; PT[30] = (unsigned long long)args.ws;
    }
    __syncthreads();
    XcdBarrier bar = xcd_barrier_post((unsigned*)(args.ws + WS_CTL) + CW_BAR, MISC + 8);

    {
        FRESH_IDS(); const WsP W = make_w(ws);
        LAS float* scr = (LAS float*)(lds + wave * 16384);
        constexpr int I_IN = 16 * (NZ / 32), I_OUT = 16 * 32, I_UP = 16 * (FF / 32), I_DN = 64 * 32, I_L = I_IN + I_OUT + I_UP + I_DN;
        for (int it = gw; it < 2 * I_L; it += NGW) {
            const int l = it / I_L; int r = it % I_L;
            if (r < I_IN) { p0_transpose_item(IN_(I_WIN) + (size_t)l * DM * NIN, NIN, DM, NZ, IN_(I_NPREMIX) + l * DM, (bf16_t*)(ws + WS_WIN) + (size_t)l * NZ * DM, scr, r, lane); continue; } r -= I_IN;
            if (r < I_OUT) { p0_transpose_item(IN_(I_WOUT) + (size_t)l * DM * DM, DM, DM, DM, nullptr, (bf16_t*)(ws + WS_WOUT) + (size_t)l * DM * DM, scr, r, lane); continue; } r -= I_OUT;
            if (r < I_UP) { p0_transpose_item(IN_(I_WUP) + (size_t)l * DM * FF, FF, DM, FF, IN_(I_NPREMLP) + l * DM, (bf16_t*)(ws + WS_WUP) + (size_t)l * FF * DM, scr, r, lane); continue; } r -= I_UP;
            p0_transpose_item(IN_(I_WDOWN) + (size_t)l * FF * DM, DM, FF, DM, nullptr, (bf16_t*)(ws + WS_WDN) + (size_t)l * DM * FF, scr, r, lane);
        }
        { const float* relb = IN_(I_RELB); for (int i = bid * NT + tid; i < 4 * 388; i += G * NT) { const int h = i / 388, s = i % 388; W.BIAS[i] = (s < 387) ? relb[BUCKET[s] * 4 + h] : 0.f; } }
        __syncthreads();
        rowpass<false, true>(lds, IN_(I_XP), IN_(I_XS), nullptr, nullptr, nullptr, IN_(I_NPREMIX), IN_(I_WIN), W.XB, W.RSTD, W.DLR, gw, NGW, tid);
    }
    xcd_barrier(bar);

#pragma unroll 1
    for (int l = 0; l < 2; ++l) {
        {
            FRESH_IDS(); const WsP W = make_w(ws);
            pg8::Gemm g{W.XB, (const bf16_t*)(ws + WS_WIN) + (size_t)l * NZ * DM, TP, NZ, DM}; pg8::StaticOrder S; S.init(TP, NZ, G, bid);
            pg8::EpiScaleBf16<0> E{W.Z, NZ, W.RSTD};
            for (int u = bid; u < NZ / 32; u += G) skinny_unit<0, DM>(lds, W.XB, (const bf16_t*)(ws + WS_WIN) + (size_t)l * NZ * DM, u * 32, W.Z, NZ, W.RSTD, tid);
#ifndef SK_GEMM
            pg8::gemm_phase<pg8::EpiScaleBf16<0>, pg8::StaticOrder, true, true>(lds, g, S, E);
#endif
        }
        xcd_barrier(bar);

        {
            FRESH_IDS(); const WsP W = make_w(ws); const LayerP L = make_l(PT, l);
            for (int tile = bid; tile < 256; tile += G) {
#ifndef SK_LRUL
                lru_local(lds, tile, L, W, out, tid);
#endif
#ifndef SK_GLAL
                gla_local(lds, tile, L, W, tid);
#endif
#ifndef SK_POOL
                pool_tile(lds, tile, L, W, out, tid);
#endif
                vt_repack(lds, tile, W, (bf16_t*)(ws + WS_VT), tid);
 }
#ifndef SK_SAMP
            for (int b = bid; b < NB; b += G) sample_mixers(lds, b, L, W, out, tid);
#endif
            for (int si = gw; si < NB * 4 * 8; si += NGW) attn_sample_part(L, W, (float*)(ws + WS_PART), si, lane);
            for (int i = bid * NT + tid; i < 2 * 2048 * 256; i += G * NT) { const int which = i >> 19, r = (i >> 8) & 2047, c = i & 255;
                out[(which ? O_PV : O_PK) + (size_t)l * 524288 + r * 256 + c] = bf2f(W.Z[(size_t)(TP - 2048 + r) * NZ + (which ? C_BV : C_BK) + c]); }
        }
        xcd_barrier(bar);

        {
            FRESH_IDS(); const WsP W = make_w(ws); LayerP L; L.l = l;
#ifndef SK_SCAN
            for (int it = bid; it < 272; it += G) { if (it < 256) gla_scan_item(lds, it, L, W, out, tid); else lru_scan_item(lds, it - 256, L, W, out, tid); }
#endif
        }
        xcd_barrier(bar);

        {
            FRESH_IDS(); const WsP W = make_w(ws); const LayerP L = make_l(PT, l);
            for (int bh = gw; bh < NB * 4; bh += NGW) attn_sample_combine(W, (const float*)(ws + WS_PART), bh, lane);
#ifndef SK_ATTN
            for (int wi0 = bid * NWAVES; wi0 < 64 * 4 * 16; wi0 += NGW) {
                const int unit = wi0 >> 4, hh = unit & 3, tb = unit >> 2;
                LAS float* BL = (LAS float*)lds;
                for (int i = tid; i < 3 * 640; i += NT) { const int p = i / 640, j = i % 640 - 256; BL[i] = (j >= 0 && j <= 128) ? W.BIAS[hh * 388 + 129 * p + j] : 0.f; }
                __syncthreads();
                attn_mfma_item(BL, W, (const bf16_t*)(ws + WS_VT), hh, tb, (wi0 + wave) & 15, lane);
                __syncthreads();
            }
#endif
            for (int tile = bid; tile < 256; tile += G) {
#ifndef SK_LRUF
                lru_final(tile, L, W, tid);
#endif
#ifndef SK_GLAF
                gla_final(lds, tile, L, W, tid);
#endif
 }
        }
        xcd_barrier(bar);

        {
            FRESH_IDS(); const WsP W = make_w(ws);
            pg8::Gemm g{W.Y, (const bf16_t*)(ws + WS_WOUT) + (size_t)l * DM * DM, TP, DM, DM}; pg8::StaticOrder S; S.init(TP, DM, G, bid);
            for (int u = bid; u < DM / 32; u += G) skinny_unit<2, DM>(lds, W.Y, (const bf16_t*)(ws + WS_WOUT) + (size_t)l * DM * DM, u * 32, W.MIX, DM, nullptr, tid);
            pg8::EpiF32 E{W.MIX, DM};
#ifndef SK_GEMM
            pg8::gemm_phase<pg8::EpiF32, pg8::StaticOrder, true, true>(lds, g, S, E);
#endif
        }
        xcd_barrier(bar);
        {
            FRESH_IDS(); const WsP W = make_w(ws);
            rowpass<true, false>(lds, l == 0 ? IN_(I_XP) : out + O_YP, l == 0 ? IN_(I_XS) : out + O_YS, out, W.MIX, IN_(I_NPOSTMIX) + l * DM, nullptr, nullptr, W.XB, W.RSTD, W.DLR, gw, NGW, tid);
        }
        xcd_barrier(bar);
        {
            FRESH_IDS(); const WsP W = make_w(ws);
            pg8::Gemm g{W.XB, (const bf16_t*)(ws + WS_WUP) + (size_t)l * FF * DM, TP, FF, DM}; pg8::StaticOrder S; S.init(TP, FF, G, bid);
            pg8::EpiScaleBf16<1> E{W.U, FF, W.RSTD};
            for (int u = bid; u < FF / 32; u += G) skinny_unit<1, DM>(lds, W.XB, (const bf16_t*)(ws + WS_WUP) + (size_t)l * FF * DM, u * 32, W.U, FF, W.RSTD, tid);
#ifndef SK_GEMM
            pg8::gemm_phase<pg8::EpiScaleBf16<1>, pg8::StaticOrder, true, true>(lds, g, S, E);
#endif
        }
        xcd_barrier(bar);
        {
            FRESH_IDS(); const WsP W = make_w(ws);
            pg8::Gemm g{W.U, (const bf16_t*)(ws + WS_WDN) + (size_t)l * DM * FF, TP, DM, FF}; pg8::StaticOrder S; S.init(TP, DM, G, bid);
            for (int u = bid; u < DM / 32; u += G) skinny_unit<2, FF>(lds, W.U, (const bf16_t*)(ws + WS_WDN) + (size_t)l * DM * FF, u * 32, W.MIX, DM, nullptr, tid);
            pg8::EpiF32 E{W.MIX, DM};
#ifndef SK_GEMM
            pg8::gemm_phase<pg8::EpiF32, pg8::StaticOrder, true, true>(lds, g, S, E);
#endif
        }
        xcd_barrier(bar);
        {
            FRESH_IDS(); const WsP W = make_w(ws);
#ifndef SK_ROWP
            if (l == 0) rowpass<true, true>(lds, out + O_YP, out + O_YS, out, W.MIX, IN_(I_NPOSTMLP) + l * DM, IN_(I_NPREMIX) + DM, IN_(I_WIN) + (size_t)DM * NIN, W.XB, W.RSTD, W.DLR, gw, NGW, tid);
            else        rowpass<true, false>(lds, out + O_YP, out + O_YS, out, W.MIX, IN_(I_NPOSTMLP) + l * DM, nullptr, nullptr, W.XB, W.RSTD, W.DLR, gw, NGW, tid);
#endif
        }
        if (l == 0) xcd_barrier(bar);
    }
    if (G == 0x7fffffff) grid.sync();
}

extern "C" void kernel_launch(void* const* d_in, const int* in_sizes, int n_in, void* d_out, int out_size, void* d_ws, size_t ws_size, hipStream_t stream) {
    static int grid = 0;
    if (grid == 0) {
        if (n_in != N_INPUTS || out_size != (int)O_END || ws_size < WS_END) { fprintf(stderr, "kernel_launch: unexpected sizes: n_in %d out %d ws %zu\n", n_in, out_size, ws_size); grid = -1; return; }
        int dev = 0, cus = 0, per_cu = 0;
        if (hipGetDevice(&dev) != hipSuccess || hipDeviceGetAttribute(&cus, hipDeviceAttributeMultiprocessorCount, dev) != hipSuccess) { grid = -1; return; }
        if (hipFuncSetAttribute((const void*)mk_fwd, hipFuncAttributeMaxDynamicSharedMemorySize, LDS_BYTES) != hipSuccess) { fprintf(stderr, "kernel_launch: hipFuncSetAttribute failed\n"); grid = -1; return; }
        if (hipOccupancyMaxActiveBlocksPerMultiprocessor(&per_cu, (const void*)mk_fwd, NT, LDS_BYTES) != hipSuccess || per_cu < 1) { fprintf(stderr, "kernel_launch: occupancy query says %d blocks per CU\n", per_cu); grid = -1; return; }
        grid = cus;
    }
    if (grid < 0) return;
    (void)hipMemsetAsync((char*)d_ws + WS_CTL, 0, CTL_ZERO_BYTES, stream);
    Args a{};
    for (int i = 0; i < N_INPUTS; ++i) a.in[i] = (const float*)d_in[i];
    a.out = (float*)d_out; a.ws = (unsigned char*)d_ws;
    void* kargs[] = {&a};
    hipError_t e = hipLaunchCooperativeKernel((const void*)mk_fwd, dim3(grid), dim3(NT), kargs, LDS_BYTES, stream);
    if (e != hipSuccess) fprintf(stderr, "cooperative launch failed: %s (grid %d)\n", hipGetErrorString(e), grid);
}
```

Before: 2.225 ms.

## Rewrite GLA output with MFMA, restructure LRU/pool loops, unroll layers, kernarg pointer loads

The GLA chunk-output stage moves from scalar LDS dot products to per-wave MFMA bf16 tiles. It reads a bf16 transposed state buffer that the scan now writes, plus a transposed V buffer. The LRU local matmul is split into two 16-token halves with prefetched weights, which lowers register pressure. The pool weights are preloaded into registers, and the layer loop is unrolled into a template instantiated per layer. Pointer-table loads now come straight from kernarg via s_load instead of an LDS table. The change also adds REP_* repeat macros for profiling, and moving GLA to bf16 lowers its precision.

After: 1.982 ms. -10.9%, faster.

```diff
diff --git a/kernel.hip b/kernel.hip
--- a/kernel.hip
+++ b/kernel.hip
@@ -206,7 +206,7 @@
 constexpr size_t WS_WIN = 2 * MiB, WS_WOUT = 11 * MiB, WS_WUP = 15 * MiB, WS_WDN = 31 * MiB;
 constexpr size_t WS_XB = 47 * MiB, WS_Z = 80 * MiB, WS_Y = 154 * MiB, WS_MIX = 187 * MiB, WS_U = 252 * MiB;
 constexpr size_t WS_RSTD = 382 * MiB, WS_DLR = 383 * MiB, WS_HLOC = 385 * MiB, WS_PCUM = 401 * MiB, WS_LAGG = 417 * MiB;
-constexpr size_t WS_GDS = 419 * MiB, WS_GDEC = 427 * MiB, WS_GB = 428 * MiB, WS_BIAS = 436 * MiB, WS_PART = 437 * MiB, WS_VT = 438 * MiB, WS_END = 463 * MiB;
+constexpr size_t WS_GDS = 419 * MiB, WS_GDEC = 427 * MiB, WS_GB = 428 * MiB, WS_BIAS = 436 * MiB, WS_PART = 437 * MiB, WS_VT = 438 * MiB, WS_DVT = 463 * MiB, WS_ST = 472 * MiB, WS_END = 477 * MiB;
 constexpr int CW_BAR = 4096;
 constexpr int LDS_BYTES = 147456, MISC_OFF = 131072 + 320;
 
@@ -378,35 +378,52 @@
     const bf16_t* zc = W.Z + C_AU + ch;
     const float w0 = L.conv_w[ch], w1 = L.conv_w[256 + ch], w2 = L.conv_w[512 + ch], w3 = L.conv_w[768 + ch], cb = L.conv_b[ch];
     float am3 = (t0 >= 3) ? bf2f(zc[(size_t)(t0 - 3) * NZ]) : 0.f, am2 = (t0 >= 3) ? bf2f(zc[(size_t)(t0 - 2) * NZ]) : 0.f, am1 = (t0 >= 3) ? bf2f(zc[(size_t)(t0 - 1) * NZ]) : 0.f;
-    float u[32];
-#pragma unroll
-    for (int tok = 0; tok < 32; ++tok) { const float a0 = bf2f(zc[(size_t)(t0 + tok) * NZ]); u[tok] = cb + w0 * am3 + w1 * am2 + w2 * am1 + w3 * a0; am3 = am2; am2 = am1; am1 = a0;
-        XT[ch * XS + half * 32 + tok] = u[tok]; }
+#pragma unroll
+    for (int tok = 0; tok < 32; ++tok) { const float a0 = bf2f(zc[(size_t)(t0 + tok) * NZ]); const float uu = cb + w0 * am3 + w1 * am2 + w2 * am1 + w3 * a0; am3 = am2; am2 = am1; am1 = a0;
+        XT[ch * XS + half * 32 + tok] = uu; }
     if (tile == 255 && half == 1) { float* o = out + O_PC + (size_t)L.l * 768 + ch; o[0] = am3; o[256] = am2; o[512] = am1; }
     __syncthreads();
-    float r[32], gi[32];
-#pragma unroll
-    for (int tok = 0; tok < 32; ++tok) { r[tok] = 0.f; gi[tok] = 0.f; }
     const float* wa = L.wa + h * 4096 + j; const float* wx = L.wx + h * 4096 + j;
-    for (int i = 0; i < 64; ++i) {
-        const float a_ = wa[i * 64], x_ = wx[i * 64];
-        const LAS f32x4* xr = (const LAS f32x4*)(XT + (h * 64 + i) * XS + half * 32);
-#pragma unroll
-        for (int q = 0; q < 8; ++q) { const f32x4 xv = xr[q];
-#pragma unroll
-            for (int e = 0; e < 4; ++e) { r[4 * q + e] += xv[e] * a_; gi[4 * q + e] += xv[e] * x_; } }
-    }
     const float ba = L.ba[ch], bx = L.bx[ch], c8 = -8.0f * log1pf(__expf(-L.lam[ch]));
     float P = 1.f, hl = 0.f;
-#pragma unroll
-    for (int tok = 0; tok < 32; ++tok) {
-        const float rr = sigmoidf_(r[tok] + ba), gg = sigmoidf_(gi[tok] + bx), la = c8 * rr, a = __expf(la);
-        const float inp = sqrtf(-expm1f(2.0f * la)) * (gg * u[tok]);
-        hl = a * hl + inp; P *= a;
-        W.HLOC[(size_t)(t0 + tok) * 256 + ch] = hl; W.PCUM[(size_t)(t0 + tok) * 256 + ch] = P;
+    int ch2 = ch; asm volatile("" : "+v"(ch2));
+    float* hp = W.HLOC + (size_t)t0 * 256 + ch2; float* pp = W.PCUM + (size_t)t0 * 256 + ch2;
+    const LAS float* up = XT + ch2 * XS + half * 32;
+#pragma unroll 1
+    for (int hf = 0; hf < 2; ++hf) {
+        float r[16], gi[16];
+#pragma unroll
+        for (int tok = 0; tok < 16; ++tok) { r[tok] = 0.f; gi[tok] = 0.f; }
+        float wa_c[8], wx_c[8], wa_n[8], wx_n[8];
+#pragma unroll
+        for (int k = 0; k < 8; ++k) { wa_c[k] = wa[k * 64]; wx_c[k] = wx[k * 64]; }
+#pragma unroll 1
+        for (int ib = 0; ib < 64; ib += 8) {
+            const int ibn = (ib + 8 < 64) ? ib + 8 : ib;
+#pragma unroll
+            for (int k = 0; k < 8; ++k) { wa_n[k] = wa[(ibn + k) * 64]; wx_n[k] = wx[(ibn + k) * 64]; }
+#pragma unroll
+            for (int k = 0; k < 8; ++k) {
+                const float a_ = wa_c[k], x_ = wx_c[k];
+                const LAS f32x4* xr = (const LAS f32x4*)(XT + (h * 64 + ib + k) * XS + half * 32 + hf * 16);
+#pragma unroll
+                for (int q = 0; q < 4; ++q) { const f32x4 xv = xr[q];
+#pragma unroll
+                    for (int e = 0; e < 4; ++e) { r[4 * q + e] += xv[e] * a_; gi[4 * q + e] += xv[e] * x_; } }
+            }
+#pragma unroll
+            for (int k = 0; k < 8; ++k) { wa_c[k] = wa_n[k]; wx_c[k] = wx_n[k]; }
+        }
+#pragma unroll
+        for (int tok = 0; tok < 16; ++tok) {
+            const float rr = sigmoidf_(r[tok] + ba), gg = sigmoidf_(gi[tok] + bx), la = c8 * rr, a = __expf(la);
+            const float inp = sqrtf(-expm1f(2.0f * la)) * (gg * up[hf * 16 + tok]);
+            hl = a * hl + inp; P *= a;
+            hp[(hf * 16 + tok) * 256] = hl; pp[(hf * 16 + tok) * 256] = P;
+        }
     }
     const int seg = tile * 2 + half;
-    W.LA[seg * 256 + ch] = P; W.LH[seg * 256 + ch] = hl;
+    W.LA[seg * 256 + ch2] = P; W.LH[seg * 256 + ch2] = hl;
     __syncthreads();
 }
 
@@ -474,14 +491,20 @@
 #pragma unroll
     for (int tok = 0; tok < 32; ++tok) acc[tok] = 0.f;
     const float* wp = L.pool_w + g * 4096 + (ch & 63);
-    for (int i = 0; i < 64; ++i) { const float w_ = wp[i * 64]; const LAS f32x4* xr = (const LAS f32x4*)(PT + (g * 64 + i) * XS + half * 32);
+    float wv[64];
+#pragma unroll
+    for (int i = 0; i < 64; ++i) wv[i] = wp[i * 64];
+#pragma unroll
+    for (int i = 0; i < 64; ++i) { const float w_ = wv[i]; const LAS f32x4* xr = (const LAS f32x4*)(PT + (g * 64 + i) * XS + half * 32);
 #pragma unroll
         for (int q = 0; q < 8; ++q) { const f32x4 xv = xr[q];
 #pragma unroll
             for (int e = 0; e < 4; ++e) acc[4 * q + e] += xv[e] * w_; } }
     const float sc = L.pool_s[ch];
-#pragma unroll
-    for (int tok = 0; tok < 32; ++tok) W.Y[(size_t)(t0 + half * 32 + tok) * DM + 512 + ch] = (bf16_t)f2bf(acc[tok] * sc);
+    int ch2 = ch; asm volatile("" : "+v"(ch2));
+    bf16_t* yp = W.Y + (size_t)(t0 + half * 32) * DM + 512 + ch2;
+#pragma unroll
+    for (int tok = 0; tok < 32; ++tok) yp[tok * DM] = (bf16_t)f2bf(acc[tok] * sc);
     __syncthreads();
 }
 
@@ -489,15 +512,16 @@
 
 typedef short bf16x8s __attribute__((ext_vector_type(8)));
 constexpr int VT_LDS_STRIDE = 258;
+template <int SRC_COL, int NPAT>
 __device__ __forceinline__ void vt_repack(LAS unsigned char* lds, int tile, const WsP& W, bf16_t* VT, int tid) {
     asm volatile("" : "+v"(tid));
     LAS bf16_t* VL = (LAS bf16_t*)lds;
     const int t0 = tile * 64;
     for (int idx = tid; idx < 64 * 128; idx += NT) { const int tok = idx >> 7, c2 = idx & 127;
-        *(LAS unsigned*)(VL + tok * VT_LDS_STRIDE + 2 * c2) = *(const unsigned*)(W.Z + (size_t)(t0 + tok) * NZ + C_BV + 2 * c2); }
+        *(LAS unsigned*)(VL + tok * VT_LDS_STRIDE + 2 * c2) = *(const unsigned*)(W.Z + (size_t)(t0 + tok) * NZ + SRC_COL + 2 * c2); }
     __syncthreads();
 #pragma unroll 4
-    for (int k = 0; k < 24; ++k) {
+    for (int k = 0; k < 8 * NPAT; ++k) {
         const int idx = tid + NT * k, p = idx >> 12, rem = idx & 4095, c = rem & 255, gq = rem >> 8;
         const int d = 1 << (2 * p);
         const int tb = (p == 0) ? 4 * gq : ((p == 1) ? (gq & 3) + 16 * (gq >> 2) : gq);
@@ -721,7 +745,7 @@
     __syncthreads();
 }
 
-__device__ __forceinline__ void gla_scan_item(LAS unsigned char* lds, int it, const LayerP& L, const WsP& W, float* out, int tid) {
+__device__ __forceinline__ void gla_scan_item(LAS unsigned char* lds, int it, const LayerP& L, const WsP& W, bf16_t* ST, float* out, int tid) {
     asm volatile("" : "+v"(tid));
     LAS float* SA = (LAS float*)lds; LAS float* SS = SA + 16;
     const int h = it >> 6, dk = (it >> 1) & 31, dv0 = (it & 1) * 32, cgp = tid >> 5, e = tid & 31;
@@ -738,7 +762,7 @@
     for (int jg = 0; jg < cgp; ++jg) Sin = SA[jg] * Sin + SS[jg * 32 + e];
     S = Sin;
 #pragma unroll
-    for (int i = 0; i < 16; ++i) { const int c = cgp * 16 + i; W.GDS[((size_t)(c * 4 + h) * 32 + dk) * 64 + dv0 + e] = S; S = d[i] * S + s[i]; }
+    for (int i = 0; i < 16; ++i) { const int c = cgp * 16 + i; W.GDS[((size_t)(c * 4 + h) * 32 + dk) * 64 + dv0 + e] = S; ST[((size_t)(c * 4 + h) * 64 + dv0 + e) * 32 + dk] = (bf16_t)f2bf(S); S = d[i] * S + s[i]; }
     if (cgp == 15) out[O_PG + (size_t)L.l * 8192 + (h * 32 + dk) * 64 + dv0 + e] = S;
     __syncthreads();
 }
@@ -772,39 +796,61 @@
         const float hv = W.HLOC[t * 256 + ch] + W.PCUM[t * 256 + ch] * hin;
         W.Y[t * DM + ch] = (bf16_t)f2bf(hv * gelu_tanh(bf2f(W.Z[t * NZ + C_AG + ch]))); }
 }
-__device__ __forceinline__ void gla_final(LAS unsigned char* lds, int c, const LayerP& L, const WsP& W, int tid) {
-    asm volatile("" : "+v"(tid));
-    LAS float* QB = (LAS float*)lds;
-    LAS float* KB = QB + 64 * 33;
-    LAS float* VS = KB + 64 * 33;
-    LAS float* SS = VS + 4096;
-    LAS float* ATT = SS + 2048;
-    const int t0 = c * 64, lane = tid & 63, wv = tid >> 6;
-    for (int h = 0; h < 4; ++h) {
-        for (int idx = tid; idx < 2048; idx += NT) { const int tok = idx >> 5, d = idx & 31; const size_t t = (size_t)(t0 + tok);
-            const float bb = W.GB[t * 128 + h * 32 + d];
-            QB[tok * 33 + d] = bf2f(W.Z[t * NZ + C_DQ + h * 32 + d]) * 0.17677669529663687f * __expf(bb);
-            KB[tok * 33 + d] = bf2f(W.Z[t * NZ + C_DK + h * 32 + d]) * __expf(-bb);
-            SS[idx] = W.GDS[((size_t)(c * 4 + h) * 32) * 64 + idx]; }
-        for (int idx = tid; idx < 4096; idx += NT) { const int tok = idx >> 6, v = idx & 63; VS[idx] = bf2f(W.Z[(size_t)(t0 + tok) * NZ + C_DV + h * 64 + v]); }
-        __syncthreads();
-#pragma unroll
-        for (int k = 0; k < 8; ++k) { const int i = wv + 8 * k, jt = lane; float a = 0.f;
-            if (jt <= i) {
-#pragma unroll
-                for (int d = 0; d < 32; ++d) a += QB[i * 33 + d] * KB[jt * 33 + d]; }
-            ATT[i * 65 + jt] = a; }
-        __syncthreads();
-#pragma unroll
-        for (int k = 0; k < 8; ++k) { const int i = wv + 8 * k, v = lane; float o = 0.f;
-            for (int jt = 0; jt <= i; ++jt) o += ATT[i * 65 + jt] * VS[jt * 64 + v];
-#pragma unroll
-            for (int d = 0; d < 32; ++d) o += QB[i * 33 + d] * SS[d * 64 + v];
-            const float ss = wave_sum(o * o); const size_t t = (size_t)(t0 + i);
-            const float y = o * rsqrtf(ss * (1.0f / 64.0f) + EPS) * L.gla_n[h * 64 + v] * siluf_(bf2f(W.Z[t * NZ + C_DR + h * 64 + v]));
-            W.Y[t * DM + 768 + h * 64 + v] = (bf16_t)f2bf(y); }
-        __syncthreads();
-    }
+__device__ __forceinline__ bf16x8s gla_scaled_frag(const bf16_t* zp, const float* bp, float sgn, float scale) {
+    const u32x4 w = *(const u32x4*)zp; const f32x4 b0 = *(const f32x4*)bp, b1 = *(const f32x4*)(bp + 4);
+    float x[8]; x[0] = bflo(w.x); x[1] = bfhi(w.x); x[2] = bflo(w.y); x[3] = bfhi(w.y); x[4] = bflo(w.z); x[5] = bfhi(w.z); x[6] = bflo(w.w); x[7] = bfhi(w.w);
+    float e[8]; e[0] = b0.x; e[1] = b0.y; e[2] = b0.z; e[3] = b0.w; e[4] = b1.x; e[5] = b1.y; e[6] = b1.z; e[7] = b1.w;
+#pragma unroll
+    for (int i = 0; i < 8; ++i) x[i] = x[i] * scale * __expf(sgn * e[i]);
+    union { bf16x8s v; unsigned u[4]; } r; r.u[0] = pk2(x[0], x[1]); r.u[1] = pk2(x[2], x[3]); r.u[2] = pk2(x[4], x[5]); r.u[3] = pk2(x[6], x[7]);
+    return r.v;
+}
+template <int IB>
+__device__ __forceinline__ void gla_final_item(const LayerP& L, const WsP& W, const bf16_t* DVT, const bf16_t* ST, int c, int h, int lane) {
+    const int q = lane & 15, g = lane >> 4;
+    const size_t tq = (size_t)c * 64 + IB * 16 + q;
+    const bf16x8s qb = gla_scaled_frag(W.Z + tq * NZ + C_DQ + h * 32 + 8 * g, W.GB + tq * 128 + h * 32 + 8 * g, 1.0f, 0.17677669529663687f);
+    f32x4 att[IB + 1];
+#pragma unroll
+    for (int jb = 0; jb <= IB; ++jb) { const size_t tj = (size_t)c * 64 + jb * 16 + q;
+        const bf16x8s kb = gla_scaled_frag(W.Z + tj * NZ + C_DK + h * 32 + 8 * g, W.GB + tj * 128 + h * 32 + 8 * g, -1.0f, 1.0f);
+        att[jb] = __builtin_amdgcn_mfma_f32_16x16x32_bf16(kb, qb, (f32x4){0.f, 0.f, 0.f, 0.f}, 0, 0, 0); }
+#pragma unroll
+    for (int e = 0; e < 4; ++e) if (4 * g + e > q) att[IB][e] = 0.f;
+    f32x4 o[4];
+#pragma unroll
+    for (int nb = 0; nb < 4; ++nb) { const bf16x8s sf = *(const bf16x8s*)(ST + ((size_t)(c * 4 + h) * 64 + 16 * nb + q) * 32 + 8 * g);
+        o[nb] = __builtin_amdgcn_mfma_f32_16x16x32_bf16(sf, qb, (f32x4){0.f, 0.f, 0.f, 0.f}, 0, 0, 0); }
+#pragma unroll
+    for (int pr = 0; pr <= IB / 2; ++pr) {
+        const int jA = 2 * pr, jB = 2 * pr + 1;
+        union { bf16x8s v; unsigned u[4]; } pf;
+        pf.u[0] = pk2(att[jA][0], att[jA][1]); pf.u[1] = pk2(att[jA][2], att[jA][3]);
+        if (jB <= IB) { pf.u[2] = pk2(att[jB <= IB ? jB : 0][0], att[jB <= IB ? jB : 0][1]); pf.u[3] = pk2(att[jB <= IB ? jB : 0][2], att[jB <= IB ? jB : 0][3]); } else { pf.u[2] = 0u; pf.u[3] = 0u; }
+#pragma unroll
+        for (int nb = 0; nb < 4; ++nb) { const bf16_t* vp = DVT + (size_t)(h * 64 + 16 * nb + q) * TP + c * 64 + 4 * g;
+            union { bf16x8s v; unsigned u[4]; } vf; const u32x2 va = *(const u32x2*)(vp + 16 * jA); vf.u[0] = va.x; vf.u[1] = va.y;
+            if (jB <= IB) { const u32x2 vb = *(const u32x2*)(vp + 16 * jB); vf.u[2] = vb.x; vf.u[3] = vb.y; } else { vf.u[2] = 0u; vf.u[3] = 0u; }
+            o[nb] = __builtin_amdgcn_mfma_f32_16x16x32_bf16(vf.v, pf.v, o[nb], 0, 0, 0); }
+    }
+    float ss = 0.f;
+#pragma unroll
+    for (int nb = 0; nb < 4; ++nb) ss += (o[nb][0] * o[nb][0] + o[nb][1] * o[nb][1]) + (o[nb][2] * o[nb][2] + o[nb][3] * o[nb][3]);
+    ss += __shfl_xor(ss, 16); ss += __shfl_xor(ss, 32);
+    const float rstd = rsqrtf(ss * (1.0f / 64.0f) + EPS);
+#pragma unroll
+    for (int nb = 0; nb < 4; ++nb) { const int dim = h * 64 + 16 * nb + 4 * g;
+        const u32x2 dr = *(const u32x2*)(W.Z + tq * NZ + C_DR + dim); const f32x4 gn = *(const f32x4*)(L.gla_n + dim);
+        const float y0 = o[nb][0] * rstd * gn.x * siluf_(bflo(dr.x)), y1 = o[nb][1] * rstd * gn.y * siluf_(bfhi(dr.x)), y2 = o[nb][2] * rstd * gn.z * siluf_(bflo(dr.y)), y3 = o[nb][3] * rstd * gn.w * siluf_(bfhi(dr.y));
+        u32x2 w; w.x = pk2(y0, y1); w.y = pk2(y2, y3); *(u32x2*)(W.Y + tq * DM + 768 + dim) = w; }
+}
+__device__ __forceinline__ void gla_final_wave(const LayerP& L, const WsP& W, const bf16_t* DVT, const bf16_t* ST, int wi, int lane) {
+    asm volatile("" : "+v"(lane));
+    const int ib = wi & 3, h = (wi >> 2) & 3, c = wi >> 4;
+    if (ib == 0) gla_final_item<0>(L, W, DVT, ST, c, h, lane);
+    else if (ib == 1) gla_final_item<1>(L, W, DVT, ST, c, h, lane);
+    else if (ib == 2) gla_final_item<2>(L, W, DVT, ST, c, h, lane);
+    else gla_final_item<3>(L, W, DVT, ST, c, h, lane);
 }
 
 typedef float f32x16 __attribute__((ext_vector_type(16)));
@@ -834,9 +880,14 @@
     __syncthreads();
 }
 
-constexpr int PT_OFF = 131072 + 1024;
-typedef volatile LAS unsigned long long* PtrTab;
-__device__ __forceinline__ unsigned long long pt_ld(PtrTab PT, int i) { const unsigned long long v = PT[i]; const unsigned lo = __builtin_amdgcn_readfirstlane((unsigned)v), hi = __builtin_amdgcn_readfirstlane((unsigned)(v >> 32)); return ((unsigned long long)hi << 32) | lo; }
+typedef int PtrTab;
+template <int BYTE_OFF> __device__ __forceinline__ unsigned long long karg_ld() {
+    unsigned long long v;
+    auto kp = __builtin_amdgcn_kernarg_segment_ptr();
+    asm volatile("s_load_dwordx2 %0, %1, %2\n\ts_waitcnt lgkmcnt(0)" : "=s"(v) : "s"(kp), "i"(BYTE_OFF));
+    return v;
+}
+#define pt_ld(PT, i) karg_ld<8 * (i)>()
 #define IN_(i) ((const float*)pt_ld(PT, (i)))
 #define FRESH_IDS() int tid = threadIdx.x; asm volatile("" : "+v"(tid)); const int lane = tid & 63; const int wave = __builtin_amdgcn_readfirstlane(tid >> 6); const int gw = bid * NWAVES + wave, NGW = G * NWAVES; (void)lane; (void)gw; (void)NGW; \
     unsigned char* ws = (unsigned char*)pt_ld(PT, 30); float* out = (float*)pt_ld(PT, 29); (void)out
@@ -859,24 +910,163 @@
     return L;
 }
 
+#ifndef REP_LRUL
+#define REP_LRUL 1
+#endif
+#ifndef REP_GLAL
+#define REP_GLAL 1
+#endif
+#ifndef REP_POOL
+#define REP_POOL 1
+#endif
+#ifndef REP_VTR
+#define REP_VTR 1
+#endif
+#ifndef REP_LRUF
+#define REP_LRUF 1
+#endif
+#ifndef REP_GLAF
+#define REP_GLAF 1
+#endif
+#ifndef REP_M1T
+#define REP_M1T 1
+#endif
+#ifndef REP_ATT
+#define REP_ATT 1
+#endif
+#ifndef REP_M3T
+#define REP_M3T 1
+#endif
+#ifndef REP_G3
+#define REP_G3 1
+#endif
+template <int l>
+__device__ __forceinline__ void layer_body(LAS unsigned char* lds, const XcdBarrier& bar, const int G, const int bid) {
+    const PtrTab PT = 0; (void)PT;
+        {
+            FRESH_IDS(); const WsP W = make_w(ws);
+            pg8::Gemm g{W.XB, (const bf16_t*)(ws + WS_WIN) + (size_t)l * NZ * DM, TP, NZ, DM}; pg8::StaticOrder S; S.init(TP, NZ, G, bid);
+            pg8::EpiScaleBf16<0> E{W.Z, NZ, W.RSTD};
+            for (int u = bid; u < NZ / 32; u += G) skinny_unit<0, DM>(lds, W.XB, (const bf16_t*)(ws + WS_WIN) + (size_t)l * NZ * DM, u * 32, W.Z, NZ, W.RSTD, tid);
+#ifndef SK_GEMM
+            pg8::gemm_phase<pg8::EpiScaleBf16<0>, pg8::StaticOrder, true, true>(lds, g, S, E);
+#endif
+        }
+        xcd_barrier(bar);
+
+        {
+            FRESH_IDS(); const WsP W = make_w(ws); const LayerP L = make_l(PT, l);
+            for (int rep_ = 0; rep_ < REP_M1T; ++rep_)
+            for (int tile = bid; tile < 256; tile += G) {
+#ifndef SK_LRUL
+                for (int r2_ = 0; r2_ < REP_LRUL; ++r2_) lru_local(lds, tile, L, W, out, tid);
+#endif
+#ifndef SK_GLAL
+                for (int r2_ = 0; r2_ < REP_GLAL; ++r2_) gla_local(lds, tile, L, W, tid);
+#endif
+#ifndef SK_POOL
+                for (int r2_ = 0; r2_ < REP_POOL; ++r2_) pool_tile(lds, tile, L, W, out, tid);
+#endif
+                for (int r2_ = 0; r2_ < REP_VTR; ++r2_) { vt_repack<C_BV, 3>(lds, tile, W, (bf16_t*)(ws + WS_VT), tid); vt_repack<C_DV, 1>(lds, tile, W, (bf16_t*)(ws + WS_DVT), tid); }
+ }
+#ifndef SK_SAMP
+            for (int b = bid; b < NB; b += G) sample_mixers(lds, b, L, W, out, tid);
+#endif
+            for (int si = gw; si < NB * 4 * 8; si += NGW) attn_sample_part(L, W, (float*)(ws + WS_PART), si, lane);
+            for (int i = bid * NT + tid; i < 2 * 2048 * 256; i += G * NT) { const int which = i >> 19, r = (i >> 8) & 2047, c = i & 255;
+                out[(which ? O_PV : O_PK) + (size_t)l * 524288 + r * 256 + c] = bf2f(W.Z[(size_t)(TP - 2048 + r) * NZ + (which ? C_BV : C_BK) + c]); }
+        }
+        xcd_barrier(bar);
+
+        {
+            FRESH_IDS(); const WsP W = make_w(ws); LayerP L; L.l = l;
+#ifndef SK_SCAN
+            for (int it = bid; it < 272; it += G) { if (it < 256) gla_scan_item(lds, it, L, W, (bf16_t*)(ws + WS_ST), out, tid); else lru_scan_item(lds, it - 256, L, W, out, tid); }
+#endif
+        }
+        xcd_barrier(bar);
+
+        {
+            FRESH_IDS(); const WsP W = make_w(ws); const LayerP L = make_l(PT, l);
+            for (int bh = gw; bh < NB * 4; bh += NGW) attn_sample_combine(W, (const float*)(ws + WS_PART), bh, lane);
+#ifndef SK_ATTN
+            for (int rep_ = 0; rep_ < REP_ATT; ++rep_)
+            for (int wi0 = bid * NWAVES; wi0 < 64 * 4 * 16; wi0 += NGW) {
+                const int unit = wi0 >> 4, hh = unit & 3, tb = unit >> 2;
+                LAS float* BL = (LAS float*)lds;
+                for (int i = tid; i < 3 * 640; i += NT) { const int p = i / 640, j = i % 640 - 256; BL[i] = (j >= 0 && j <= 128) ? W.BIAS[hh * 388 + 129 * p + j] : 0.f; }
+                __syncthreads();
+                attn_mfma_item(BL, W, (const bf16_t*)(ws + WS_VT), hh, tb, (wi0 + wave) & 15, lane);
+                __syncthreads();
+            }
+#endif
+#ifndef SK_GLAF
+            for (int r2_ = 0; r2_ < REP_GLAF; ++r2_) for (int wi = gw; wi < 256 * 16; wi += NGW) gla_final_wave(L, W, (const bf16_t*)(ws + WS_DVT), (const bf16_t*)(ws + WS_ST), wi, lane);
+#endif
+            for (int rep_ = 0; rep_ < REP_M3T; ++rep_)
+            for (int tile = bid; tile < 256; tile += G) {
+#ifndef SK_LRUF
+                for (int r2_ = 0; r2_ < REP_LRUF; ++r2_) lru_final(tile, L, W, tid);
+#endif
+ }
+        }
+        xcd_barrier(bar);
+
+        {
+            FRESH_IDS(); const WsP W = make_w(ws);
+            pg8::Gemm g{W.Y, (const bf16_t*)(ws + WS_WOUT) + (size_t)l * DM * DM, TP, DM, DM}; pg8::StaticOrder S; S.init(TP, DM, G, bid);
+            for (int u = bid; u < DM / 32; u += G) skinny_unit<2, DM>(lds, W.Y, (const bf16_t*)(ws + WS_WOUT) + (size_t)l * DM * DM, u * 32, W.MIX, DM, nullptr, tid);
+            pg8::EpiF32 E{W.MIX, DM};
+#ifndef SK_GEMM
+            pg8::gemm_phase<pg8::EpiF32, pg8::StaticOrder, true, true>(lds, g, S, E);
+#endif
+        }
+        xcd_barrier(bar);
+        {
+            FRESH_IDS(); const WsP W = make_w(ws);
+            rowpass<true, false>(lds, l == 0 ? IN_(I_XP) : out + O_YP, l == 0 ? IN_(I_XS) : out + O_YS, out, W.MIX, IN_(I_NPOSTMIX) + l * DM, nullptr, nullptr, W.XB, W.RSTD, W.DLR, gw, NGW, tid);
+        }
+        xcd_barrier(bar);
+        {
+            FRESH_IDS(); const WsP W = make_w(ws);
+            pg8::Gemm g{W.XB, (const bf16_t*)(ws + WS_WUP) + (size_t)l * FF * DM, TP, FF, DM}; pg8::StaticOrder S; S.init(TP, FF, G, bid);
+            pg8::EpiScaleBf16<1> E{W.U, FF, W.RSTD};
+            for (int u = bid; u < FF / 32; u += G) skinny_unit<1, DM>(lds, W.XB, (const bf16_t*)(ws + WS_WUP) + (size_t)l * FF * DM, u * 32, W.U, FF, W.RSTD, tid);
+#ifndef SK_GEMM
+            for (int rep_ = 0; rep_ < REP_G3; ++rep_)
+            pg8::gemm_phase<pg8::EpiScaleBf16<1>, pg8::StaticOrder, true, true>(lds, g, S, E);
+#endif
+        }
+        xcd_barrier(bar);
+        {
+            FRESH_IDS(); const WsP W = make_w(ws);
+            pg8::Gemm g{W.U, (const bf16_t*)(ws + WS_WDN) + (size_t)l * DM * FF, TP, DM, FF}; pg8::StaticOrder S; S.init(TP, DM, G, bid);
+            for (int u = bid; u < DM / 32; u += G) skinny_unit<2, FF>(lds, W.U, (const bf16_t*)(ws + WS_WDN) + (size_t)l * DM * FF, u * 32, W.MIX, DM, nullptr, tid);
+            pg8::EpiF32 E{W.MIX, DM};
+#ifndef SK_GEMM
+            pg8::gemm_phase<pg8::EpiF32, pg8::StaticOrder, true, true>(lds, g, S, E);
+#endif
+        }
+        xcd_barrier(bar);
+        {
+            FRESH_IDS(); const WsP W = make_w(ws);
+#ifndef SK_ROWP
+            if (l == 0) rowpass<true, true>(lds, out + O_YP, out + O_YS, out, W.MIX, IN_(I_NPOSTMLP) + l * DM, IN_(I_NPREMIX) + DM, IN_(I_WIN) + (size_t)DM * NIN, W.XB, W.RSTD, W.DLR, gw, NGW, tid);
+            else        rowpass<true, false>(lds, out + O_YP, out + O_YS, out, W.MIX, IN_(I_NPOSTMLP) + l * DM, nullptr, nullptr, W.XB, W.RSTD, W.DLR, gw, NGW, tid);
+#endif
+        }
+        if (l == 0) xcd_barrier(bar);
+
+}
+
 __global__ void __launch_bounds__(NT, 2) mk_fwd(Args args) {
     extern __shared__ __attribute__((aligned(16))) unsigned char lds_raw[];
     LAS unsigned char* lds = (LAS unsigned char*)lds_raw;
     cg::grid_group grid = cg::this_grid();
     const int G = gridDim.x, bid = blockIdx.x;
     volatile LAS unsigned* MISC = (volatile LAS unsigned*)(lds + MISC_OFF);
-    PtrTab PT = (PtrTab)(lds + PT_OFF);
+    const PtrTab PT = 0; (void)PT;
     if (threadIdx.x < 32) MISC[threadIdx.x] = 0u;
-    if (threadIdx.x == 64) {
-        PT[0] = (unsigned long long)args.in[0]; PT[1] = (unsigned long long)args.in[1]; PT[2] = (unsigned long long)args.in[2]; PT[3] = (unsigned long long)args.in[3];
-        PT[4] = (unsigned long long)args.in[4]; PT[5] = (unsigned long long)args.in[5]; PT[6] = (unsigned long long)args.in[6]; PT[7] = (unsigned long long)args.in[7];
-        PT[8] = (unsigned long long)args.in[8]; PT[9] = (unsigned long long)args.in[9]; PT[10] = (unsigned long long)args.in[10]; PT[11] = (unsigned long long)args.in[11];
-        PT[12] = (unsigned long long)args.in[12]; PT[13] = (unsigned long long)args.in[13]; PT[14] = (unsigned long long)args.in[14]; PT[15] = (unsigned long long)args.in[15];
-        PT[16] = (unsigned long long)args.in[16]; PT[17] = (unsigned long long)args.in[17]; PT[18] = (unsigned long long)args.in[18]; PT[19] = (unsigned long long)args.in[19];
-        PT[20] = (unsigned long long)args.in[20]; PT[21] = (unsigned long long)args.in[21]; PT[22] = (unsigned long long)args.in[22]; PT[23] = (unsigned long long)args.in[23];
-        PT[24] = (unsigned long long)args.in[24]; PT[25] = (unsigned long long)args.in[25]; PT[26] = (unsigned long long)args.in[26]; PT[27] = (unsigned long long)args.in[27];
-        PT[28] = (unsigned long long)args.in[28]; PT[29] = (unsigned long long)args.out; PT[30] = (unsigned long long)args.ws;
-    }
     __syncthreads();
     XcdBarrier bar = xcd_barrier_post((unsigned*)(args.ws + WS_CTL) + CW_BAR, MISC + 8);
 
@@ -897,118 +1087,8 @@
     }
     xcd_barrier(bar);
 
-#pragma unroll 1
-    for (int l = 0; l < 2; ++l) {
-        {
-            FRESH_IDS(); const WsP W = make_w(ws);
-            pg8::Gemm g{W.XB, (const bf16_t*)(ws + WS_WIN) + (size_t)l * NZ * DM, TP, NZ, DM}; pg8::StaticOrder S; S.init(TP, NZ, G, bid);
-            pg8::EpiScaleBf16<0> E{W.Z, NZ, W.RSTD};
-            for (int u = bid; u < NZ / 32; u += G) skinny_unit<0, DM>(lds, W.XB, (const bf16_t*)(ws + WS_WIN) + (size_t)l * NZ * DM, u * 32, W.Z, NZ, W.RSTD, tid);
-#ifndef SK_GEMM
-            pg8::gemm_phase<pg8::EpiScaleBf16<0>, pg8::StaticOrder, true, true>(lds, g, S, E);
-#endif
-        }
-        xcd_barrier(bar);
-
-        {
-            FRESH_IDS(); const WsP W = make_w(ws); const LayerP L = make_l(PT, l);
-            for (int tile = bid; tile < 256; tile += G) {
-#ifndef SK_LRUL
-                lru_local(lds, tile, L, W, out, tid);
-#endif
-#ifndef SK_GLAL
-                gla_local(lds, tile, L, W, tid);
-#endif
-#ifndef SK_POOL
-                pool_tile(lds, tile, L, W, out, tid);
-#endif
-                vt_repack(lds, tile, W, (bf16_t*)(ws + WS_VT), tid);
- }
-#ifndef SK_SAMP
-            for (int b = bid; b < NB; b += G) sample_mixers(lds, b, L, W, out, tid);
-#endif
-            for (int si = gw; si < NB * 4 * 8; si += NGW) attn_sample_part(L, W, (float*)(ws + WS_PART), si, lane);
-            for (int i = bid * NT + tid; i < 2 * 2048 * 256; i += G * NT) { const int which = i >> 19, r = (i >> 8) & 2047, c = i & 255;
-                out[(which ? O_PV : O_PK) + (size_t)l * 524288 + r * 256 + c] = bf2f(W.Z[(size_t)(TP - 2048 + r) * NZ + (which ? C_BV : C_BK) + c]); }
-        }
-        xcd_barrier(bar);
-
-        {
-            FRESH_IDS(); const WsP W = make_w(ws); LayerP L; L.l = l;
-#ifndef SK_SCAN
-            for (int it = bid; it < 272; it += G) { if (it < 256) gla_scan_item(lds, it, L, W, out, tid); else lru_scan_item(lds, it - 256, L, W, out, tid); }
-#endif
-        }
-        xcd_barrier(bar);
-
-        {
-            FRESH_IDS(); const WsP W = make_w(ws); const LayerP L = make_l(PT, l);
-            for (int bh = gw; bh < NB * 4; bh += NGW) attn_sample_combine(W, (const float*)(ws + WS_PART), bh, lane);
-#ifndef SK_ATTN
-            for (int wi0 = bid * NWAVES; wi0 < 64 * 4 * 16; wi0 += NGW) {
-                const int unit = wi0 >> 4, hh = unit & 3, tb = unit >> 2;
-                LAS float* BL = (LAS float*)lds;
-                for (int i = tid; i < 3 * 640; i += NT) { const int p = i / 640, j = i % 640 - 256; BL[i] = (j >= 0 && j <= 128) ? W.BIAS[hh * 388 + 129 * p + j] : 0.f; }
-                __syncthreads();
-                attn_mfma_item(BL, W, (const bf16_t*)(ws + WS_VT), hh, tb, (wi0 + wave) & 15, lane);
-                __syncthreads();
-            }
-#endif
-            for (int tile = bid; tile < 256; tile += G) {
-#ifndef SK_LRUF
-                lru_final(tile, L, W, tid);
-#endif
-#ifndef SK_GLAF
-                gla_final(lds, tile, L, W, tid);
-#endif
- }
-        }
-        xcd_barrier(bar);
-
-        {
-            FRESH_IDS(); const WsP W = make_w(ws);
-            pg8::Gemm g{W.Y, (const bf16_t*)(ws + WS_WOUT) + (size_t)l * DM * DM, TP, DM, DM}; pg8::StaticOrder S; S.init(TP, DM, G, bid);
-            for (int u = bid; u < DM / 32; u += G) skinny_unit<2, DM>(lds, W.Y, (const bf16_t*)(ws + WS_WOUT) + (size_t)l * DM * DM, u * 32, W.MIX, DM, nullptr, tid);
-            pg8::EpiF32 E{W.MIX, DM};
-#ifndef SK_GEMM
-            pg8::gemm_phase<pg8::EpiF32, pg8::StaticOrder, true, true>(lds, g, S, E);
-#endif
-        }
-        xcd_barrier(bar);
-        {
-            FRESH_IDS(); const WsP W = make_w(ws);
-            rowpass<true, false>(lds, l == 0 ? IN_(I_XP) : out + O_YP, l == 0 ? IN_(I_XS) : out + O_YS, out, W.MIX, IN_(I_NPOSTMIX) + l * DM, nullptr, nullptr, W.XB, W.RSTD, W.DLR, gw, NGW, tid);
-        }
-        xcd_barrier(bar);
-        {
-            FRESH_IDS(); const WsP W = make_w(ws);
-            pg8::Gemm g{W.XB, (const bf16_t*)(ws + WS_WUP) + (size_t)l * FF * DM, TP, FF, DM}; pg8::StaticOrder S; S.init(TP, FF, G, bid);
-            pg8::EpiScaleBf16<1> E{W.U, FF, W.RSTD};
-            for (int u = bid; u < FF / 32; u += G) skinny_unit<1, DM>(lds, W.XB, (const bf16_t*)(ws + WS_WUP) + (size_t)l * FF * DM, u * 32, W.U, FF, W.RSTD, tid);
-#ifndef SK_GEMM
-            pg8::gemm_phase<pg8::EpiScaleBf16<1>, pg8::StaticOrder, true, true>(lds, g, S, E);
-#endif
-        }
-        xcd_barrier(bar);
-        {
-            FRESH_IDS(); const WsP W = make_w(ws);
-            pg8::Gemm g{W.U, (const bf16_t*)(ws + WS_WDN) + (size_t)l * DM * FF, TP, DM, FF}; pg8::StaticOrder S; S.init(TP, DM, G, bid);
-            for (int u = bid; u < DM / 32; u += G) skinny_unit<2, FF>(lds, W.U, (const bf16_t*)(ws + WS_WDN) + (size_t)l * DM * FF, u * 32, W.MIX, DM, nullptr, tid);
-            pg8::EpiF32 E{W.MIX, DM};
-#ifndef SK_GEMM
-            pg8::gemm_phase<pg8::EpiF32, pg8::StaticOrder, true, true>(lds, g, S, E);
-#endif
-        }
-        xcd_barrier(bar);
-        {
-            FRESH_IDS(); const WsP W = make_w(ws);
-#ifndef SK_ROWP
-            if (l == 0) rowpass<true, true>(lds, out + O_YP, out + O_YS, out, W.MIX, IN_(I_NPOSTMLP) + l * DM, IN_(I_NPREMIX) + DM, IN_(I_WIN) + (size_t)DM * NIN, W.XB, W.RSTD, W.DLR, gw, NGW, tid);
-            else        rowpass<true, false>(lds, out + O_YP, out + O_YS, out, W.MIX, IN_(I_NPOSTMLP) + l * DM, nullptr, nullptr, W.XB, W.RSTD, W.DLR, gw, NGW, tid);
-#endif
-        }
-        if (l == 0) xcd_barrier(bar);
-    }
+    layer_body<0>(lds, bar, G, bid);
+    layer_body<1>(lds, bar, G, bid);
     if (G == 0x7fffffff) grid.sync();
 }
 
```
